# Optimization experiments

Measured on AMD Instinct MI355X. Metric: run time of the kernel, lower is better.

## Reference

```python
"""Two-layer bidirectional hybrid encoder trunk (Hymba-style parallel head groups).

Each layer, with post-LayerNorm DeepNorm residuals:
  proj = h @ W_in                                  (one combined input projection)
  columns split into: retention head group | S5 channel groups | windowed-GQA head group
  mix  = concat(retention, S5, windowed attention) @ W_out   (one output projection)
  h    = LN(alpha*h + mix)
  h    = LN(alpha*h + ExpertChoiceSwiGLU(h))
Inputs:  x (BATCH, SEQ, D_MODEL) float32 plus per-layer parameter stacks (leading dim DEPTH).
Output:  (BATCH, SEQ, D_MODEL).
"""
import math
import jax, jax.numpy as jnp
from jax import lax

D_MODEL = 1024
BATCH = 4
SEQ = 4096
DEPTH = 2

D_MIX = D_MODEL
RET_WIDTH = D_MIX // 4
SSM_WIDTH = D_MIX // 4
ATT_WIDTH = D_MIX // 2
RET_DK = 64
RET_DV = 64
RET_HEADS = RET_WIDTH // RET_DV
RET_CHUNK = 128
SSM_CPG = 16
SSM_GROUPS = SSM_WIDTH // SSM_CPG
SSM_STATE = 64
ATT_HEAD_DIM = 64
ATT_HEADS = ATT_WIDTH // ATT_HEAD_DIM
ATT_KV_HEADS = 2
ATT_GQ = ATT_HEADS // ATT_KV_HEADS
KV_WIDTH = ATT_KV_HEADS * ATT_HEAD_DIM
ATT_WINDOW = 128
ATT_BLOCK = 128
D_IN = 4 * RET_WIDTH + SSM_WIDTH + ATT_WIDTH + 2 * KV_WIDTH
N_EXPERTS = 16
EXPERT_FF = 2 * D_MODEL
EC_FACTOR = 2
DEEPNORM_ALPHA = (2.0 * DEPTH) ** 0.25
DEEPNORM_BETA = (8.0 * DEPTH) ** -0.25
LN_EPS = 1e-5
NEG_INF = -1e30


def _split_points():
    sizes = (RET_WIDTH, RET_WIDTH, RET_WIDTH, RET_WIDTH, SSM_WIDTH, ATT_WIDTH, KV_WIDTH, KV_WIDTH)
    points, acc = [], 0
    for s in sizes[:-1]:
        acc += s
        points.append(acc)
    return points


def layer_norm(x, g, b):
    xf = x.astype(jnp.float32)
    mu = jnp.mean(xf, axis=-1, keepdims=True)
    var = jnp.mean(jnp.square(xf - mu), axis=-1, keepdims=True)
    y = (xf - mu) * lax.rsqrt(var + LN_EPS) * g.astype(jnp.float32) + b.astype(jnp.float32)
    return y.astype(x.dtype)


def retention(q, k, v, g, theta):
    """Bidirectional multi-scale retention, chunkwise-recurrent form.
    out_n = sum_{m<=n} gf^(n-m) q_n.k_m v_m + sum_{m>n} gb^(m-n) q_n.k_m v_m, per head.
    q,k,v,g: (B, L, RET_WIDTH); theta: (2, RET_HEADS) decay logits (forward, backward)."""
    f32 = jnp.float32
    bsz, seq, _ = q.shape
    nc = seq // RET_CHUNK
    log_gamma = jax.nn.log_sigmoid(theta.astype(f32))
    lg_f, lg_b = log_gamma[0], log_gamma[1]
    shp = (bsz, nc, RET_CHUNK, RET_HEADS, RET_DK)
    qc = q.astype(f32).reshape(shp)
    kc = k.astype(f32).reshape(shp) * RET_DK ** -0.5
    vc = v.astype(f32).reshape(bsz, nc, RET_CHUNK, RET_HEADS, RET_DV)
    pos = jnp.arange(RET_CHUNK, dtype=f32)
    dist = pos[:, None] - pos[None, :]
    adist = jnp.abs(dist)
    dmat = jnp.where(dist >= 0, jnp.exp(lg_f[:, None, None] * adist),
                     jnp.exp(lg_b[:, None, None] * adist))
    scores = jnp.einsum('bcihd,bcjhd->bchij', qc, kc) * dmat
    inner = jnp.einsum('bchij,bcjhe->bcihe', scores, vc)
    w_f = jnp.exp(lg_f[None, :] * (RET_CHUNK - 1 - pos)[:, None])
    w_b = jnp.exp(lg_b[None, :] * pos[:, None])
    kv_f = jnp.einsum('bcjhd,bcjhe->cbhde', kc * w_f[:, :, None], vc)
    kv_b = jnp.einsum('bcjhd,bcjhe->cbhde', kc * w_b[:, :, None], vc)
    dec_f = jnp.exp(lg_f * RET_CHUNK)[None, :, None, None]
    dec_b = jnp.exp(lg_b * RET_CHUNK)[None, :, None, None]
    zero = jnp.zeros((bsz, RET_HEADS, RET_DK, RET_DV), f32)
    _, state_f = lax.scan(lambda s, kv: (dec_f * s + kv, s), zero, kv_f)
    _, state_b = lax.scan(lambda s, kv: (dec_b * s + kv, s), zero, kv_b, reverse=True)
    q_f = qc * jnp.exp(lg_f[None, :] * (pos + 1.0)[:, None])[:, :, None]
    q_b = qc * jnp.exp(lg_b[None, :] * (RET_CHUNK - pos)[:, None])[:, :, None]
    out = (inner + jnp.einsum('bcihd,cbhde->bcihe', q_f, state_f)
           + jnp.einsum('bcihd,cbhde->bcihe', q_b, state_b))
    mu = jnp.mean(out, axis=-1, keepdims=True)
    var = jnp.mean(jnp.square(out - mu), axis=-1, keepdims=True)
    out = ((out - mu) * lax.rsqrt(var + LN_EPS)).reshape(bsz, seq, RET_WIDTH)
    return (jax.nn.silu(g.astype(f32)) * out).astype(q.dtype)


def _ssm_combine(e1, e2):
    a1, b1 = e1
    a2, b2 = e2
    return a2 * a1, a2 * b1 + b2


def s5_mixer(u, lam_re, lam_im, log_step, b_re, b_im, c_re, c_im, d, w_glu, b_glu):
    """Bidirectional S5: 16-channel groups, each driving a 64-dim complex diagonal state (MIMO).
    u: (B, L, SSM_WIDTH); lam_*: (2, G, P); log_step: (2, G); b_*: (G, P, CPG);
    c_*: (2, G, CPG, P); d: (SSM_WIDTH,); w_glu: (SSM_WIDTH, SSM_WIDTH); b_glu: (SSM_WIDTH,)."""
    f32 = jnp.float32
    bsz, seq, _ = u.shape
    lam = lax.complex(lam_re.astype(f32), lam_im.astype(f32))
    step = jnp.exp(log_step.astype(f32))[..., None]
    lam_bar = jnp.exp(lam * step)
    b = lax.complex(b_re.astype(f32), b_im.astype(f32))
    b_bar = ((lam_bar - 1.0) / lam)[..., None] * b[None]
    uf = u.astype(f32)
    ug = uf.reshape(bsz, seq, SSM_GROUPS, SSM_CPG).astype(jnp.complex64)
    bu = jnp.einsum('blgc,rgpc->rblgp', ug, b_bar)
    bu = jnp.stack([bu[0], bu[1][:, ::-1]])
    a = jnp.broadcast_to(lam_bar[:, None, None], bu.shape)
    _, states = lax.associative_scan(_ssm_combine, (a, bu), axis=2)
    states = jnp.stack([states[0], states[1][:, ::-1]])
    c = lax.complex(c_re.astype(f32), c_im.astype(f32))
    y = jnp.einsum('rgcp,rblgp->blgc', c, states).real.reshape(bsz, seq, SSM_WIDTH)
    y = jax.nn.gelu(y + d.astype(f32) * uf)
    gate = jax.nn.sigmoid(y @ w_glu.astype(f32) + b_glu.astype(f32))
    return (y * gate).astype(u.dtype)


def window_sink_attention(q, k, v, sink):
    """Windowed GQA (|t-s| <= ATT_WINDOW) with ALiBi and a learned per-head sink logit,
    computed over banded blocks: each 128-query block sees its own and both neighbouring key blocks.
    q: (B, L, ATT_WIDTH); k, v: (B, L, KV_WIDTH); sink: (ATT_HEADS,)."""
    f32 = jnp.float32
    bsz, seq, _ = q.shape
    nc = seq // ATT_BLOCK
    qb = q.reshape(bsz, nc, ATT_BLOCK, ATT_KV_HEADS, ATT_GQ, ATT_HEAD_DIM) * ATT_HEAD_DIM ** -0.5
    pad = ((0, 0), (1, 1), (0, 0), (0, 0), (0, 0))
    kp = jnp.pad(k.reshape(bsz, nc, ATT_BLOCK, ATT_KV_HEADS, ATT_HEAD_DIM), pad)
    vp = jnp.pad(v.reshape(bsz, nc, ATT_BLOCK, ATT_KV_HEADS, ATT_HEAD_DIM), pad)
    kb = jnp.concatenate([kp[:, :-2], kp[:, 1:-1], kp[:, 2:]], axis=2)
    vb = jnp.concatenate([vp[:, :-2], vp[:, 1:-1], vp[:, 2:]], axis=2)
    scores = jnp.einsum('bcqkgd,bcskd->bckgqs', qb, kb).astype(f32)
    span = jnp.arange(3 * ATT_BLOCK)
    rel = span[None, :] - ATT_BLOCK - jnp.arange(ATT_BLOCK)[:, None]
    spos = jnp.arange(nc)[:, None] * ATT_BLOCK - ATT_BLOCK + span[None, :]
    valid = (jnp.abs(rel) <= ATT_WINDOW)[None] & ((spos >= 0) & (spos < seq))[:, None, :]
    slopes = jnp.exp2(-8.0 * jnp.arange(1, ATT_HEADS + 1, dtype=f32) / ATT_HEADS)
    slopes = slopes.reshape(ATT_KV_HEADS, ATT_GQ)[None, None, :, :, None, None]
    scores = scores - slopes * jnp.abs(rel).astype(f32)
    scores = jnp.where(valid[None, :, None, None], scores, NEG_INF)
    sink_f = sink.astype(f32).reshape(ATT_KV_HEADS, ATT_GQ)[None, None, :, :, None, None]
    m = jnp.maximum(jnp.max(scores, axis=-1, keepdims=True), sink_f)
    p = jnp.exp(scores - m)
    denom = jnp.sum(p, axis=-1, keepdims=True) + jnp.exp(sink_f - m)
    probs = (p / denom).astype(v.dtype)
    out = jnp.einsum('bckgqs,bcskd->bcqkgd', probs, vb)
    return out.reshape(bsz, seq, ATT_WIDTH)


def expert_choice_ffn(x, router_w, w_gate, w_up, w_down):
    """Expert-choice routed SwiGLU: per request group (batch row), each expert takes its
    top-C tokens by softmax affinity, C = EC_FACTOR * SEQ / N_EXPERTS.
    x: (B, L, D); router_w: (D, E); w_gate, w_up: (E, D, F); w_down: (E, F, D)."""
    bsz, seq, _ = x.shape
    cap = EC_FACTOR * seq // N_EXPERTS
    logits = jnp.einsum('bld,de->ble', x, router_w).astype(jnp.float32)
    aff = jax.nn.softmax(logits, axis=-1)
    gates, idx = lax.top_k(jnp.swapaxes(aff, 1, 2), cap)
    bidx = jnp.arange(bsz)[:, None, None]
    xs = x[bidx, idx]
    hdn = jax.nn.silu(jnp.einsum('becd,edf->becf', xs, w_gate)) * jnp.einsum('becd,edf->becf', xs, w_up)
    out = jnp.einsum('becf,efd->becd', hdn, w_down) * gates[..., None]
    return jnp.zeros_like(x).at[bidx, idx].add(out.astype(x.dtype))


def setup_inputs(seed: int = 0) -> dict:
    key = jax.random.key(seed)
    ks = jax.random.split(key, 26)
    f32 = jnp.float32

    def nrm(k, shape, scale):
        return scale * jax.random.normal(k, shape, f32)

    x = nrm(ks[0], (BATCH, SEQ, D_MODEL), 1.0)
    ln_in_g = 1.0 + nrm(ks[1], (D_MODEL,), 0.02)
    ln_in_b = nrm(ks[2], (D_MODEL,), 0.02)
    col_scale = jnp.concatenate([
        jnp.ones((2 * RET_WIDTH,), f32), jnp.full((RET_WIDTH,), DEEPNORM_BETA, f32),
        jnp.ones((RET_WIDTH + SSM_WIDTH + ATT_WIDTH + KV_WIDTH,), f32),
        jnp.full((KV_WIDTH,), DEEPNORM_BETA, f32)])
    w_in = nrm(ks[3], (DEPTH, D_MODEL, D_IN), D_MODEL ** -0.5) * col_scale
    p_decay = 1.0 - jnp.exp2(-5.0 - jnp.arange(RET_HEADS, dtype=f32))
    ret_theta = jnp.log(p_decay / (1.0 - p_decay))[None, None, :] + nrm(ks[4], (DEPTH, 2, RET_HEADS), 0.05)
    ssm_lambda_re = -0.5 + nrm(ks[5], (DEPTH, 2, SSM_GROUPS, SSM_STATE), 0.01)
    ssm_lambda_im = jnp.pi * jnp.arange(SSM_STATE, dtype=f32) + nrm(ks[6], (DEPTH, 2, SSM_GROUPS, SSM_STATE), 0.01)
    ssm_log_step = jax.random.uniform(ks[7], (DEPTH, 2, SSM_GROUPS), f32, math.log(1e-3), math.log(1e-1))
    ssm_b_re = nrm(ks[8], (DEPTH, SSM_GROUPS, SSM_STATE, SSM_CPG), (2.0 * SSM_CPG) ** -0.5)
    ssm_b_im = nrm(ks[9], (DEPTH, SSM_GROUPS, SSM_STATE, SSM_CPG), (2.0 * SSM_CPG) ** -0.5)
    ssm_c_re = nrm(ks[10], (DEPTH, 2, SSM_GROUPS, SSM_CPG, SSM_STATE), (4.0 * SSM_STATE) ** -0.5)
    ssm_c_im = nrm(ks[11], (DEPTH, 2, SSM_GROUPS, SSM_CPG, SSM_STATE), (4.0 * SSM_STATE) ** -0.5)
    ssm_d = nrm(ks[12], (DEPTH, SSM_WIDTH), 1.0)
    ssm_w_glu = nrm(ks[13], (DEPTH, SSM_WIDTH, SSM_WIDTH), SSM_WIDTH ** -0.5)
    ssm_b_glu = nrm(ks[14], (DEPTH, SSM_WIDTH), 0.02)
    attn_sink = nrm(ks[15], (DEPTH, ATT_HEADS), 1.0)
    w_out = nrm(ks[16], (DEPTH, D_MIX, D_MODEL), D_MIX ** -0.5 * DEEPNORM_BETA)
    ln1_g = 1.0 + nrm(ks[17], (DEPTH, D_MODEL), 0.02)
    ln1_b = nrm(ks[18], (DEPTH, D_MODEL), 0.02)
    router_w = nrm(ks[19], (DEPTH, D_MODEL, N_EXPERTS), D_MODEL ** -0.5)
    exp_w_gate = nrm(ks[20], (DEPTH, N_EXPERTS, D_MODEL, EXPERT_FF), D_MODEL ** -0.5)
    exp_w_up = nrm(ks[21], (DEPTH, N_EXPERTS, D_MODEL, EXPERT_FF), D_MODEL ** -0.5 * DEEPNORM_BETA)
    exp_w_down = nrm(ks[22], (DEPTH, N_EXPERTS, EXPERT_FF, D_MODEL), EXPERT_FF ** -0.5 * DEEPNORM_BETA)
    ln2_g = 1.0 + nrm(ks[23], (DEPTH, D_MODEL), 0.02)
    ln2_b = nrm(ks[24], (DEPTH, D_MODEL), 0.02)
    return {"x": x, "ln_in_g": ln_in_g, "ln_in_b": ln_in_b, "w_in": w_in, "ret_theta": ret_theta,
            "ssm_lambda_re": ssm_lambda_re, "ssm_lambda_im": ssm_lambda_im, "ssm_log_step": ssm_log_step,
            "ssm_b_re": ssm_b_re, "ssm_b_im": ssm_b_im, "ssm_c_re": ssm_c_re, "ssm_c_im": ssm_c_im,
            "ssm_d": ssm_d, "ssm_w_glu": ssm_w_glu, "ssm_b_glu": ssm_b_glu, "attn_sink": attn_sink,
            "w_out": w_out, "ln1_g": ln1_g, "ln1_b": ln1_b, "router_w": router_w,
            "exp_w_gate": exp_w_gate, "exp_w_up": exp_w_up, "exp_w_down": exp_w_down,
            "ln2_g": ln2_g, "ln2_b": ln2_b}


def reference(x, ln_in_g, ln_in_b, w_in, ret_theta, ssm_lambda_re, ssm_lambda_im, ssm_log_step,
              ssm_b_re, ssm_b_im, ssm_c_re, ssm_c_im, ssm_d, ssm_w_glu, ssm_b_glu, attn_sink,
              w_out, ln1_g, ln1_b, router_w, exp_w_gate, exp_w_up, exp_w_down, ln2_g, ln2_b):
    h = layer_norm(x, ln_in_g, ln_in_b)
    for l in range(DEPTH):
        proj = jnp.einsum('bld,de->ble', h, w_in[l])
        rq, rk, rv, rg, su, aq, ak, av = jnp.split(proj, _split_points(), axis=-1)
        y_ret = retention(rq, rk, rv, rg, ret_theta[l])
        y_ssm = s5_mixer(su, ssm_lambda_re[l], ssm_lambda_im[l], ssm_log_step[l], ssm_b_re[l], ssm_b_im[l],
                         ssm_c_re[l], ssm_c_im[l], ssm_d[l], ssm_w_glu[l], ssm_b_glu[l])
        y_att = window_sink_attention(aq, ak, av, attn_sink[l])
        mix = jnp.einsum('ble,ed->bld', jnp.concatenate([y_ret, y_ssm, y_att], axis=-1), w_out[l])
        h = layer_norm(DEEPNORM_ALPHA * h + mix, ln1_g[l], ln1_b[l])
        ffn = expert_choice_ffn(h, router_w[l], exp_w_gate[l], exp_w_up[l], exp_w_down[l])
        h = layer_norm(DEEPNORM_ALPHA * h + ffn, ln2_g[l], ln2_b[l])
    return h
```

## Files before the change

### kernel.hip

```cpp
#include <hip/hip_runtime.h>
#include <hip/hip_cooperative_groups.h>
#include <cstdio>
#include <cstdint>
namespace cg = cooperative_groups;
namespace pg8 {
#define PG8_LAS __attribute__((address_space(3)))
typedef unsigned short bf16_t;
typedef short bf16x8 __attribute__((ext_vector_type(8)));
typedef float f32x4 __attribute__((ext_vector_type(4)));
typedef unsigned u32x4 __attribute__((ext_vector_type(4)));
constexpr int BM = 256, BK = 64, HALF = 128, HTB = HALF * BK * 2  , STAGE_BYTES = 8 * HTB, NXCD = 8, WGM = 8;

__host__ __device__ __forceinline__ int lds_byte(int r, int c) { const int st = (r >> 4) * 2 + (c >> 5), rr = r & 15, cc = c & 31, ob = rr * 64 + cc * 2; return st * 1024 + (ob ^ (((ob >> 9) & 1) << 5)); }
__host__ __device__ __forceinline__ void stage_rc(int b, int& R, int& C) { const int st = b / 1024, sb = b % 1024, swz = sb ^ (((sb >> 9) & 1) << 5); R = (st >> 1) * 16 + swz / 64; C = (st & 1) * 32 + (swz % 64) / 2; }
__host__ __device__ __forceinline__ int perm32(int rho) { const int n = rho >> 4, i = rho & 15; return 8 * (i >> 2) + 4 * n + (i & 3); }

struct Unit { int pm, pn; };
struct Gemm { const bf16_t* A; const bf16_t* Bt; int M, N, K; };

struct StaticOrder {
    int nM, nN, nwg, G, c;
    __host__ __device__ void init(int M, int N, int G_, int c_) { nM = M / BM; nN = N / BM; nwg = nM * nN; G = G_; c = c_; }
    __host__ __device__ bool next(int i, Unit& u) const {
        const long L = (long)i * G + c; if (L >= nwg) return false;
        int wgid = (int)L; { const int q = nwg / NXCD, r = nwg % NXCD, xcd = wgid % NXCD, off = wgid / NXCD; wgid = (xcd < r ? xcd * (q + 1) : r * (q + 1) + (xcd - r) * q) + off; }
        const int nig = WGM * nN, gid = wgid / nig, fm = gid * WGM, gsz = (nM - fm) < WGM ? (nM - fm) : WGM;
        u.pm = fm + ((wgid % nig) % gsz); u.pn = (wgid % nig) / gsz; return true;
    }
    __device__ __forceinline__ void a_ready(const Unit&) const {}
    __device__ __forceinline__ void done(const Unit&) const {}
};

__device__ __forceinline__ unsigned cvt_pk_bf16(float lo, float hi) { unsigned r; asm volatile("v_cvt_pk_bf16_f32 %0, %1, %2" : "=v"(r) : "v"(lo), "v"(hi)); return r; }
typedef unsigned u32x2 __attribute__((ext_vector_type(2)));

struct GroupedOrder {
    int upe, nNe, nwg, G, c;
    __host__ __device__ void init(int nNe_, int G_, int c_) { nNe = nNe_; upe = 8 * nNe_; nwg = 16 * upe; G = G_; c = c_; }
    __host__ __device__ bool next(int i, Unit& u) const {
        const long L = (long)i * G + c; if (L >= nwg) return false;
        int wgid = (int)L; { const int q = nwg / NXCD, r = nwg % NXCD, xcd = wgid % NXCD, off = wgid / NXCD; wgid = (xcd < r ? xcd * (q + 1) : r * (q + 1) + (xcd - r) * q) + off; }
        const int e = wgid / upe, rr = wgid % upe;
        u.pm = e * 8 + (rr & 7); u.pn = e * nNe + (rr >> 3); return true;
    }
    __device__ __forceinline__ void a_ready(const Unit&) const {}
    __device__ __forceinline__ void done(const Unit&) const {}
};

struct EpiStoreBf16 {
    static constexpr bool PERM = true, AFTER_DRAIN = false;
    bf16_t* O; int ldc;
    __device__ __forceinline__ void operator()(const f32x4 (&acc)[2][2][4][2], const Unit& u, int wr, int wc, int fr, int fq) const {
        const int row0 = u.pm * BM + wr * 64 + fr, col0 = u.pn * BM + wc * 32 + 8 * fq;
#pragma unroll
        for (int ai = 0; ai < 2; ++ai)
#pragma unroll
            for (int m = 0; m < 4; ++m) { bf16_t* rowp = O + (size_t)(row0 + ai * HALF + m * 16) * ldc + col0;
#pragma unroll
                for (int bj = 0; bj < 2; ++bj) { const f32x4 v0 = acc[ai][bj][m][0], v1 = acc[ai][bj][m][1];
                    u32x4 w; w.x = cvt_pk_bf16(v0[0], v0[1]); w.y = cvt_pk_bf16(v0[2], v0[3]); w.z = cvt_pk_bf16(v1[0], v1[1]); w.w = cvt_pk_bf16(v1[2], v1[3]);
                    *(u32x4*)(rowp + bj * HALF) = w; } }
    }
};
struct EpiResF32 {
    static constexpr bool PERM = false, AFTER_DRAIN = false;
    const float* base; float* O; int ldc; float alpha;
    __device__ __forceinline__ void operator()(const f32x4 (&acc)[2][2][4][2], const Unit& u, int wr, int wc, int fr, int fq) const {
        const int row0 = u.pm * BM + wr * 64 + fr, col0 = u.pn * BM + wc * 32 + 4 * fq;
#pragma unroll
        for (int ai = 0; ai < 2; ++ai)
#pragma unroll
            for (int m = 0; m < 4; ++m) { const size_t ro = (size_t)(row0 + ai * HALF + m * 16) * ldc + col0;
#pragma unroll
                for (int bj = 0; bj < 2; ++bj)
#pragma unroll
                    for (int n = 0; n < 2; ++n) { const f32x4 b = *(const f32x4*)(base + ro + bj * HALF + 16 * n); *(f32x4*)(O + ro + bj * HALF + 16 * n) = b * alpha + acc[ai][bj][m][n]; } }
    }
};
struct EpiSwiGLU {
    static constexpr bool PERM = true, AFTER_DRAIN = false;
    bf16_t* O; int ldc; int ntn;
    __device__ __forceinline__ void operator()(const f32x4 (&acc)[2][2][4][2], const Unit& u, int wr, int wc, int fr, int fq) const {
        const int row0 = u.pm * BM + wr * 64 + fr, col0 = ((u.pn % ntn) * BM + wc * 32 + 8 * fq) >> 1;
#pragma unroll
        for (int ai = 0; ai < 2; ++ai)
#pragma unroll
            for (int m = 0; m < 4; ++m) { bf16_t* rowp = O + (size_t)(row0 + ai * HALF + m * 16) * ldc + col0;
#pragma unroll
                for (int bj = 0; bj < 2; ++bj) { const f32x4 v0 = acc[ai][bj][m][0], v1 = acc[ai][bj][m][1];
                    const float h0 = v0[0] / (1.f + __expf(-v0[0])) * v0[1], h1 = v0[2] / (1.f + __expf(-v0[2])) * v0[3];
                    const float h2 = v1[0] / (1.f + __expf(-v1[0])) * v1[1], h3 = v1[2] / (1.f + __expf(-v1[2])) * v1[3];
                    u32x2 w; w.x = cvt_pk_bf16(h0, h1); w.y = cvt_pk_bf16(h2, h3);
                    *(u32x2*)(rowp + bj * (HALF / 2)) = w; } }
    }
};
struct EpiScaleRow {
    static constexpr bool PERM = true, AFTER_DRAIN = false;
    bf16_t* O; int ldc; int ntn; const float* gate;
    __device__ __forceinline__ void operator()(const f32x4 (&acc)[2][2][4][2], const Unit& u, int wr, int wc, int fr, int fq) const {
        const int row0 = u.pm * BM + wr * 64 + fr, col0 = (u.pn % ntn) * BM + wc * 32 + 8 * fq;
#pragma unroll
        for (int ai = 0; ai < 2; ++ai)
#pragma unroll
            for (int m = 0; m < 4; ++m) { const int row = row0 + ai * HALF + m * 16; const float gsc = gate[row]; bf16_t* rowp = O + (size_t)row * ldc + col0;
#pragma unroll
                for (int bj = 0; bj < 2; ++bj) { const f32x4 v0 = acc[ai][bj][m][0] * gsc, v1 = acc[ai][bj][m][1] * gsc;
                    u32x4 w; w.x = cvt_pk_bf16(v0[0], v0[1]); w.y = cvt_pk_bf16(v0[2], v0[3]); w.z = cvt_pk_bf16(v1[0], v1[1]); w.w = cvt_pk_bf16(v1[2], v1[3]);
                    *(u32x4*)(rowp + bj * HALF) = w; } }
    }
};

template <class Epi, class Sched, bool ALIGN_EPI = false, bool SP2 = false>
__device__ __forceinline__ void gemm_phase(PG8_LAS unsigned char* lds, const Gemm g, const Sched& S, const Epi& E) {
    int tid_ = threadIdx.x; asm volatile("" : "+v"(tid_)); const int tid = tid_, wid = __builtin_amdgcn_readfirstlane(tid >> 6), lane = tid & 63, wr = wid >> 2, wc = wid & 3, fr = lane & 15, fq = lane >> 4;
    const int K = g.K, nt = K / BK;
    unsigned voffA[2], voffB[2];
#pragma unroll
    for (int i = 0; i < 2; ++i) { int R, C; stage_rc(tid * 16 + i * 8192, R, C); const int Rb = Epi::PERM ? ((R & ~31) + perm32(R & 31)) : R;
        voffA[i] = (unsigned)(R * K + C) * 2u; voffB[i] = (unsigned)(Rb * K + C) * 2u; }
    const size_t kstep = (size_t)(BK * 2);
    const size_t hstep = (size_t)HALF * K * 2;
    const size_t tstep = 2 * hstep;
    const unsigned ldsw = (unsigned)wid * 1024u;
    const int aoff = lds_byte(wr * 64 + fr, fq * 8), boff = lds_byte(wc * 32 + fr, fq * 8);
#define PG8_SA(b, h) (((b) * 2 + (h)) * HTB)
#define PG8_SB(b, h) ((4 + (b) * 2 + (h)) * HTB)
#define PG8_STAGE(bufoff, gbase, voff) do { _Pragma("unroll") for (int _i = 0; _i < 2; ++_i) \
        __builtin_amdgcn_global_load_lds((const unsigned*)((const char*)(gbase) + (voff)[_i]), (PG8_LAS unsigned*)(lds + (bufoff) + ldsw + _i * 8192), 16, 0, 0); } while (0)
#define PG8_LDA(dst, b, h) do { _Pragma("unroll") for (int m = 0; m < 4; ++m) _Pragma("unroll") for (int k = 0; k < 2; ++k) dst[m][k] = *(const PG8_LAS bf16x8*)(lds + PG8_SA(b, h) + aoff + m * 2048 + k * 1024); } while (0)
#define PG8_LDB(dst, b, h) do { _Pragma("unroll") for (int n = 0; n < 2; ++n) _Pragma("unroll") for (int k = 0; k < 2; ++k) dst[n][k] = *(const PG8_LAS bf16x8*)(lds + PG8_SB(b, h) + boff + n * 2048 + k * 1024); } while (0)
#define PG8_MMA(ai, bj, At, Bt) do { __builtin_amdgcn_s_setprio(1); _Pragma("unroll") for (int m = 0; m < 4; ++m) _Pragma("unroll") for (int n = 0; n < 2; ++n) _Pragma("unroll") for (int k = 0; k < 2; ++k) \
        acc[ai][bj][m][n] = __builtin_amdgcn_mfma_f32_16x16x32_bf16(Bt[n][k], At[m][k], acc[ai][bj][m][n], 0, 0, 0); __builtin_amdgcn_s_setprio(0); } while (0)
#define PG8_WAIT_V(n) asm volatile("s_waitcnt vmcnt(" #n ")" ::: "memory")
#define PG8_WAIT_L(n) asm volatile("s_waitcnt lgkmcnt(" #n ")" ::: "memory")
#define PG8_BAR __builtin_amdgcn_s_barrier()
#define PG8_SCHED __builtin_amdgcn_sched_barrier(0)
    Unit cur, nxt; int ui = 0;
    if (!S.next(0, cur)) return;
    f32x4 acc[2][2][4][2];
#pragma unroll
    for (int a = 0; a < 2; ++a)
#pragma unroll
        for (int b = 0; b < 2; ++b)
#pragma unroll
            for (int m = 0; m < 4; ++m)
#pragma unroll
                for (int n = 0; n < 2; ++n) acc[a][b][m][n] = (f32x4){0.f, 0.f, 0.f, 0.f};
    bf16x8 At[4][2], B0[2][2], B1[2][2];
    const char* cA = (const char*)g.A + (size_t)cur.pm * tstep; const char* cB = (const char*)g.Bt + (size_t)cur.pn * tstep;
    S.a_ready(cur);
    if constexpr (SP2) {
        PG8_STAGE(PG8_SB(0, 0), cB, voffB); PG8_STAGE(PG8_SB(0, 1), cB + hstep, voffB); PG8_STAGE(PG8_SA(0, 0), cA, voffA); PG8_STAGE(PG8_SA(0, 1), cA + hstep, voffA);
        if (wr == 1) PG8_BAR;
        PG8_WAIT_V(2); PG8_BAR;
        PG8_STAGE(PG8_SB(1, 0), cB + kstep, voffB); PG8_STAGE(PG8_SA(1, 0), cA + kstep, voffA); PG8_STAGE(PG8_SB(1, 1), cB + hstep + kstep, voffB);
        PG8_WAIT_V(6); PG8_BAR;
    } else {
        PG8_STAGE(PG8_SB(0, 0), cB, voffB); PG8_STAGE(PG8_SA(0, 0), cA, voffA); PG8_STAGE(PG8_SB(0, 1), cB + hstep, voffB); PG8_STAGE(PG8_SA(0, 1), cA + hstep, voffA);
        if (wr == 1) PG8_BAR;
        PG8_WAIT_V(4); PG8_BAR;
        PG8_STAGE(PG8_SB(1, 0), cB + kstep, voffB); PG8_STAGE(PG8_SA(1, 0), cA + kstep, voffA); PG8_STAGE(PG8_SB(1, 1), cB + hstep + kstep, voffB);
        PG8_WAIT_V(6); PG8_BAR;
    }
    for (;;) {
        const bool has_next = S.next(ui + 1, nxt);
        const char* nA = has_next ? (const char*)g.A + (size_t)nxt.pm * tstep : cA; const char* nB = has_next ? (const char*)g.Bt + (size_t)nxt.pn * tstep : cB;
        for (int t = 0; t < nt; t += 2) {
            const bool last = (t == nt - 2);
            const char* a1 = cA + (size_t)(t + 1) * kstep;
            const char* a2 = last ? nA : cA + (size_t)(t + 2) * kstep; const char* b2 = last ? nB : cB + (size_t)(t + 2) * kstep;
            const char* a3 = a2 + kstep; const char* b3 = b2 + kstep;
            if (last && has_next) S.a_ready(nxt);
            if constexpr (SP2) {
            PG8_LDB(B0, 0, 0); PG8_LDB(B1, 0, 1); PG8_SCHED; PG8_LDA(At, 0, 0); PG8_STAGE(PG8_SA(1, 1), a1 + hstep, voffA);
            PG8_WAIT_V(8); PG8_WAIT_L(0); PG8_BAR; PG8_MMA(0, 0, At, B0); PG8_MMA(0, 1, At, B1); PG8_BAR; PG8_SCHED;
            PG8_LDA(At, 0, 1); PG8_STAGE(PG8_SB(0, 0), b2, voffB); PG8_STAGE(PG8_SB(0, 1), b2 + hstep, voffB); PG8_STAGE(PG8_SA(0, 0), a2, voffA);
            PG8_WAIT_V(8); PG8_WAIT_L(0); PG8_BAR; PG8_MMA(1, 0, At, B0); PG8_MMA(1, 1, At, B1); PG8_BAR; PG8_SCHED;
            PG8_LDB(B0, 1, 0); PG8_LDB(B1, 1, 1); PG8_SCHED; PG8_LDA(At, 1, 0); PG8_STAGE(PG8_SA(0, 1), a2 + hstep, voffA);
            PG8_WAIT_V(8); PG8_WAIT_L(0); PG8_BAR; PG8_MMA(0, 0, At, B0); PG8_MMA(0, 1, At, B1); PG8_BAR; PG8_SCHED;
            PG8_LDA(At, 1, 1); PG8_STAGE(PG8_SB(1, 0), b3, voffB); PG8_STAGE(PG8_SB(1, 1), b3 + hstep, voffB); PG8_STAGE(PG8_SA(1, 0), a3, voffA);
            PG8_WAIT_V(8); PG8_WAIT_L(0); PG8_BAR; PG8_MMA(1, 0, At, B0); PG8_MMA(1, 1, At, B1); PG8_BAR; PG8_SCHED;
            } else {
            PG8_LDB(B0, 0, 0); PG8_SCHED; PG8_LDA(At, 0, 0); PG8_STAGE(PG8_SA(1, 1), a1 + hstep, voffA);
            PG8_WAIT_L(8); PG8_BAR; PG8_WAIT_L(0); PG8_MMA(0, 0, At, B0); PG8_BAR; PG8_SCHED;
            PG8_LDB(B1, 0, 1); PG8_STAGE(PG8_SB(0, 0), b2, voffB);
            PG8_BAR; PG8_WAIT_L(0); PG8_MMA(0, 1, At, B1); PG8_BAR;
            PG8_LDA(At, 0, 1); PG8_STAGE(PG8_SA(0, 0), a2, voffA);
            PG8_BAR; PG8_WAIT_L(0); PG8_MMA(1, 0, At, B0); PG8_BAR; PG8_SCHED;
            PG8_STAGE(PG8_SB(0, 1), b2 + hstep, voffB);
            PG8_WAIT_V(6); PG8_BAR; PG8_MMA(1, 1, At, B1); PG8_BAR;
            PG8_LDB(B0, 1, 0); PG8_SCHED; PG8_LDA(At, 1, 0); PG8_STAGE(PG8_SA(0, 1), a2 + hstep, voffA);
            PG8_WAIT_L(8); PG8_BAR; PG8_WAIT_L(0); PG8_MMA(0, 0, At, B0); PG8_BAR; PG8_SCHED;
            PG8_LDB(B1, 1, 1); PG8_STAGE(PG8_SB(1, 0), b3, voffB);
            PG8_BAR; PG8_WAIT_L(0); PG8_MMA(0, 1, At, B1); PG8_BAR;
            PG8_LDA(At, 1, 1); PG8_STAGE(PG8_SA(1, 0), a3, voffA);
            PG8_BAR; PG8_WAIT_L(0); PG8_MMA(1, 0, At, B0); PG8_BAR; PG8_SCHED;
            PG8_STAGE(PG8_SB(1, 1), b3 + hstep, voffB);
            PG8_WAIT_V(6); PG8_BAR; PG8_MMA(1, 1, At, B1); PG8_BAR;
            }
        }
        if constexpr (ALIGN_EPI) { if (wr == 0) PG8_BAR; }
        if constexpr (!Epi::AFTER_DRAIN) { E(acc, cur, wr, wc, fr, fq); S.done(cur); }
        if (!has_next) break;
#pragma unroll
        for (int a = 0; a < 2; ++a)
#pragma unroll
            for (int b = 0; b < 2; ++b)
#pragma unroll
                for (int m = 0; m < 4; ++m)
#pragma unroll
                    for (int n = 0; n < 2; ++n) acc[a][b][m][n] = (f32x4){0.f, 0.f, 0.f, 0.f};
        cur = nxt; cA = nA; cB = nB; ++ui;
        if constexpr (ALIGN_EPI) { if (wr == 1) PG8_BAR; }
    }
    PG8_WAIT_V(0);
    if constexpr (!ALIGN_EPI) { if (wr == 0) PG8_BAR; }
    PG8_BAR;
    if constexpr (Epi::AFTER_DRAIN) { E.fused(acc, cur, wr, wc, fr, fq, lds, wid, lane); S.done(cur); }
#undef PG8_SA
#undef PG8_SB
#undef PG8_STAGE
#undef PG8_LDA
#undef PG8_LDB
#undef PG8_MMA
#undef PG8_WAIT_V
#undef PG8_WAIT_L
#undef PG8_BAR
#undef PG8_SCHED
}
}

using pg8::bf16_t; using pg8::bf16x8; using pg8::f32x4; using pg8::u32x4; using pg8::u32x2;
#define LAS __attribute__((address_space(3)))
typedef short bf16x4 __attribute__((ext_vector_type(4)));

constexpr int NB = 4, SEQ = 4096, DM = 1024, MTOK = NB * SEQ, DIN = 2048, NE = 16, FF = 2048, CAP = 512, NROWX = NE * NB * CAP;
constexpr float ALPHA = 1.41421356237309515f, LN_EPS = 1e-5f;
constexpr int NWAVES = 8, NTHR = 512;
constexpr int LDS_BYTES = 147456;
constexpr int S5T = 32, S5NCH = SEQ / S5T;

constexpr size_t MiB = 1u << 20;
constexpr size_t WS_WIN = 0, WS_WOUT = 8 * MiB, WS_WGLU = 12 * MiB, WS_S5TAB = 13 * MiB, WS_AFFT = 14 * MiB, WS_IDX = 15 * MiB, WS_GATE = 16 * MiB, WS_SLOT = 17 * MiB, WS_BAR = 18 * MiB, WS_S5BT = 19 * MiB;
constexpr size_t WS_WGU = 32 * MiB, WS_WD = 288 * MiB, WS_H32 = 416 * MiB, WS_HBF = 480 * MiB, WS_RA = 512 * MiB  , WS_RB = 576 * MiB  ;
constexpr size_t WS_HDN = 640 * MiB, WS_KVF = 768 * MiB, WS_KVB = 776 * MiB, WS_STF = 784 * MiB, WS_STB = 792 * MiB, WS_S5E = 800 * MiB, WS_S5C = 808 * MiB, WS_END = 816 * MiB;

struct Args { const float* in[25]; float* out; unsigned char* ws; int ph_lo, ph_hi; };

typedef __bf16 bf16x2_hw __attribute__((ext_vector_type(2)));
typedef float f32x2_hw __attribute__((ext_vector_type(2)));
__device__ __forceinline__ unsigned pk2(float lo, float hi) { const f32x2_hw v = {lo, hi}; const bf16x2_hw b = __builtin_convertvector(v, bf16x2_hw); return __builtin_bit_cast(unsigned, b); }
__device__ __forceinline__ unsigned f2bf(float f) { return pk2(f, 0.f) & 0xffffu; }
__device__ __forceinline__ float bflo(unsigned w) { return __uint_as_float(w << 16); }
__device__ __forceinline__ float bfhi(unsigned w) { return __uint_as_float(w & 0xffff0000u); }
__device__ __forceinline__ f32x4 mfma16(bf16x8 a, bf16x8 b, f32x4 c) { return __builtin_amdgcn_mfma_f32_16x16x32_bf16(a, b, c, 0, 0, 0); }
__device__ __forceinline__ float wave_sum(float v) {
#pragma unroll
    for (int o = 1; o < 64; o <<= 1) v += __shfl_xor(v, o);
    return v;
}
__device__ __forceinline__ bf16x8 pack8(const f32x4& a, const f32x4& b) {
    u32x4 w; w.x = pk2(a[0], a[1]); w.y = pk2(a[2], a[3]); w.z = pk2(b[0], b[1]); w.w = pk2(b[2], b[3]);
    return __builtin_bit_cast(bf16x8, w);
}
__device__ __forceinline__ bf16x8 cat8(bf16x4 lo, bf16x4 hi) { bf16x8 r; r[0] = lo[0]; r[1] = lo[1]; r[2] = lo[2]; r[3] = lo[3]; r[4] = hi[0]; r[5] = hi[1]; r[6] = hi[2]; r[7] = hi[3]; return r; }
#define LDS_WAIT() asm volatile("s_waitcnt lgkmcnt(0)" ::: "memory")

struct ConvItem { const float* srcp; bf16_t* dstp; int N; int rstep; };
__device__ __forceinline__ ConvItem conv_decode(const Args& a, int it, int lane) {
    constexpr int I3 = 16384, I4 = 16384, I5 = 16384, I0 = 1024, I1 = 512;
    unsigned char* ws = a.ws;
    const float* src; bf16_t* dst; int K, N, rmul = 1, ro = 0, kb, nb;
    int r = it;
    if (r < I3 + I4) { const int up = r >= I3; r -= up ? I3 : 0; const int mat = r >> 9, q = r & 511; src = (up ? a.in[21] : a.in[20]) + (size_t)mat * DM * FF; dst = (bf16_t*)(ws + WS_WGU) + (size_t)mat * 2 * FF * DM; K = DM; N = FF; rmul = 2; ro = up; kb = q >> 5; nb = q & 31; }
    else { r -= I3 + I4;
        if (r < I5) { const int mat = r >> 9, q = r & 511; src = a.in[22] + (size_t)mat * FF * DM; dst = (bf16_t*)(ws + WS_WD) + (size_t)mat * DM * FF; K = FF; N = DM; kb = q >> 4; nb = q & 15; }
        else { r -= I5;
            if (r < I0) { const int mat = r >> 9, q = r & 511; src = a.in[3] + (size_t)mat * DM * DIN; dst = (bf16_t*)(ws + WS_WIN) + (size_t)mat * DIN * DM; K = DM; N = DIN; kb = q >> 5; nb = q & 31; }
            else { r -= I0;
                if (r < I1) { const int mat = r >> 8, q = r & 255; src = a.in[16] + (size_t)mat * DM * DM; dst = (bf16_t*)(ws + WS_WOUT) + (size_t)mat * DM * DM; K = DM; N = DM; kb = q >> 4; nb = q & 15; }
                else { r -= I1; const int mat = r >> 4, q = r & 15; src = a.in[13] + (size_t)mat * 65536; dst = (bf16_t*)(ws + WS_WGLU) + (size_t)mat * 65536; K = 256; N = 256; kb = q >> 2; nb = q & 3; } } } }
    ConvItem c; c.N = N;
    c.srcp = src + (size_t)(kb * 64 + (lane >> 4)) * N + nb * 64 + (lane & 15) * 4;
    c.dstp = dst + (size_t)((nb * 64) * rmul + ro) * K + kb * 64; c.rstep = rmul * K;
    return c;
}
__device__ __forceinline__ void conv_load(const ConvItem& c, f32x4 (&v)[16]) {
#pragma unroll
    for (int i = 0; i < 16; ++i) v[i] = __builtin_nontemporal_load((const f32x4*)(c.srcp + (size_t)(i * 4) * c.N));
}
__device__ __forceinline__ void conv_store(const ConvItem& c, const f32x4 (&v)[16], LAS float* scr, int lane) {
    const int r4 = lane >> 4, c4 = (lane & 15) * 4;
#pragma unroll
    for (int i = 0; i < 16; ++i) { const int kk = i * 4 + r4; *(LAS f32x4*)(scr + kk * 68 + (c4 ^ (((kk >> 3) & 7) * 4))) = v[i]; }
    LDS_WAIT();
    const int cc = lane & 7, nl = lane >> 3;
#pragma unroll
    for (int p = 0; p < 8; ++p) {
        const int n = nl + 8 * p;
        const LAS float* s = scr + (8 * cc) * 68 + (n ^ (4 * cc));
        u32x4 o; o.x = pk2(s[0], s[68]); o.y = pk2(s[2 * 68], s[3 * 68]); o.z = pk2(s[4 * 68], s[5 * 68]); o.w = pk2(s[6 * 68], s[7 * 68]);
        *(u32x4*)(c.dstp + (size_t)n * c.rstep + 8 * cc) = o;
    }
    LDS_WAIT();
}
__device__ __forceinline__ void sincos_rev(double f, double& sn, double& cs) {
    const double a = f * 6.283185307179586476925;
    const double q = rint(a * 0.636619772367581343);
    const double r = a - q * 1.570796326794896619;
    const double r2 = r * r;
    double s = -7.6471637318198164759e-13; s = s * r2 + 1.6059043836821614599e-10; s = s * r2 - 2.5052108385441718775e-8; s = s * r2 + 2.7557319223985890653e-6;
    s = s * r2 - 1.9841269841269841270e-4; s = s * r2 + 8.3333333333333333333e-3; s = s * r2 - 1.6666666666666666667e-1; s = s * r2 * r + r;
    double c = 4.7794773323873852974e-14; c = c * r2 - 1.1470745597729724714e-11; c = c * r2 + 2.0876756987868098979e-9; c = c * r2 - 2.7557319223985890653e-7;
    c = c * r2 + 2.4801587301587301587e-5; c = c * r2 - 1.3888888888888888889e-3; c = c * r2 + 4.1666666666666666667e-2; c = c * r2 - 0.5; c = c * r2 + 1.0;
    const int qi = ((int)q) & 3;
    sn = (qi == 0) ? s : (qi == 1) ? c : (qi == 2) ? -s : -c;
    cs = (qi == 0) ? c : (qi == 1) ? -s : (qi == 2) ? -c : s;
}
__device__ __forceinline__ double exp_small(double x) {
    const double y = x * (1.0 / 64.0);
    double e = 1.0 / 479001600.0;
    e = e * y + 1.0 / 39916800.0; e = e * y + 1.0 / 3628800.0; e = e * y + 1.0 / 362880.0; e = e * y + 1.0 / 40320.0; e = e * y + 1.0 / 5040.0; e = e * y + 1.0 / 720.0;
    e = e * y + 1.0 / 120.0; e = e * y + 1.0 / 24.0; e = e * y + 1.0 / 6.0; e = e * y + 0.5; e = e * y + 1.0; e = e * y + 1.0;
#pragma unroll
    for (int i = 0; i < 6; ++i) e = e * e;
    return e;
}
__device__ __forceinline__ void s5_coefs(const Args& a, int t, double& br, double& bi, double& cr, double& ci, double& tr, double& ti) {
    const int g = (t >> 6) & 15, lr = t >> 10;
    const double lre = (double)a.in[5][t], lim = (double)a.in[6][t];
    const double step = exp_small((double)a.in[7][lr * 16 + g]);
    const double ar = lre * step, th = lim * step;
    const double rev = th * 0.15915494309189533577; const double fr = rev - rint(rev);
    double sn, cs; sincos_rev(fr, sn, cs);
    const double mag = exp_small(ar);
    br = mag * cs; bi = mag * sn;
    const double nr = br - 1.0, ni = bi, den = lre * lre + lim * lim;
    cr = (nr * lre + ni * lim) / den; ci = (ni * lre - nr * lim) / den;
    const double rev2 = rev * (double)S5T; const double fr2 = rev2 - rint(rev2);
    double sn2, cs2; sincos_rev(fr2, sn2, cs2);
    const double mag2 = exp_small(ar * (double)S5T);
    tr = mag2 * cs2; ti = mag2 * sn2;
}
__device__ __forceinline__ void s5_table_entry(const Args& a, int t) {
    double br, bi, cr, ci, tr, ti; s5_coefs(a, t, br, bi, cr, ci, tr, ti);
    float* o = (float*)(a.ws + WS_S5TAB) + (size_t)t * 8;
    o[0] = (float)br; o[1] = (float)bi; o[2] = (float)cr; o[3] = (float)ci; o[4] = (float)tr; o[5] = (float)ti; o[6] = 0.f; o[7] = 0.f;
}
__device__ __forceinline__ void s5_bt_row(const Args& a, int t) {
    const int l = t >> 12, g = (t >> 8) & 15, n = t & 255, r = n >> 7, p = (n >> 1) & 63, ri = n & 1;
    double br, bi, cr, ci, tr, ti; s5_coefs(a, ((l * 2 + r) * 16 + g) * 64 + p, br, bi, cr, ci, tr, ti);
    const float crf = (float)cr, cif = (float)ci;
    const float* bre = a.in[8] + (size_t)((l * 16 + g) * 64 + p) * 16; const float* bim = a.in[9] + (size_t)((l * 16 + g) * 64 + p) * 16;
    u32x4 o[2];
#pragma unroll
    for (int h = 0; h < 2; ++h) {
        const f32x4 x0 = *(const f32x4*)(bre + 8 * h), x1 = *(const f32x4*)(bre + 8 * h + 4), y0 = *(const f32x4*)(bim + 8 * h), y1 = *(const f32x4*)(bim + 8 * h + 4);
        float v[8];
#pragma unroll
        for (int k = 0; k < 4; ++k) { v[k] = ri ? (crf * y0[k] + cif * x0[k]) : (crf * x0[k] - cif * y0[k]); v[4 + k] = ri ? (crf * y1[k] + cif * x1[k]) : (crf * x1[k] - cif * y1[k]); }
        o[h].x = pk2(v[0], v[1]); o[h].y = pk2(v[2], v[3]); o[h].z = pk2(v[4], v[5]); o[h].w = pk2(v[6], v[7]);
    }
    u32x4* dst = (u32x4*)((bf16_t*)(a.ws + WS_S5BT) + (size_t)t * 32);
    dst[0] = o[0]; dst[1] = o[1]; dst[2] = (u32x4){0u, 0u, 0u, 0u}; dst[3] = (u32x4){0u, 0u, 0u, 0u};
}
__device__ __forceinline__ void ln_rows4(f32x4 (&v)[4], const float* __restrict__ g, const float* __restrict__ bt, int lane) {
    float s = 0.f;
#pragma unroll
    for (int j = 0; j < 4; ++j) s += (v[j][0] + v[j][1]) + (v[j][2] + v[j][3]);
    const float mean = wave_sum(s) * (1.f / DM); float s2 = 0.f;
#pragma unroll
    for (int j = 0; j < 4; ++j) { v[j] = v[j] - mean; s2 += (v[j][0] * v[j][0] + v[j][1] * v[j][1]) + (v[j][2] * v[j][2] + v[j][3] * v[j][3]); }
    const float rstd = 1.f / sqrtf(wave_sum(s2) * (1.f / DM) + LN_EPS);
#pragma unroll
    for (int j = 0; j < 4; ++j) { const f32x4 gv = ((const f32x4*)g)[lane + 64 * j], bv = ((const f32x4*)bt)[lane + 64 * j]; v[j] = v[j] * rstd * gv + bv; }
}
__device__ __forceinline__ void store_row(const f32x4 (&v)[4], float* o32, bf16_t* obf, int lane) {
#pragma unroll
    for (int j = 0; j < 4; ++j) {
        if (o32) ((f32x4*)o32)[lane + 64 * j] = v[j];
        if (obf) { u32x2 w; w.x = pk2(v[j][0], v[j][1]); w.y = pk2(v[j][2], v[j][3]); ((u32x2*)obf)[lane + 64 * j] = w; }
    }
}
__device__ __forceinline__ void phase_p0(const Args& a, LAS unsigned char* lds, int tid) {
    const int lane = tid & 63, wave = tid >> 6;
    const int gw = blockIdx.x * NWAVES + wave, NGW = gridDim.x * NWAVES;
    LAS float* scr = (LAS float*)(lds + wave * 17408);
    unsigned char* ws = a.ws;
    constexpr int NIT = 16384 * 3 + 1024 + 512 + 32;
    if (gw < NIT) {
        ConvItem cur = conv_decode(a, gw, lane);
        f32x4 v[16]; conv_load(cur, v);
        for (int it = gw; it < NIT; it += NGW) {
            const bool more = (it + NGW) < NIT;
            ConvItem nxt = cur; f32x4 vn[16];
            if (more) { nxt = conv_decode(a, it + NGW, lane); conv_load(nxt, vn); }
            conv_store(cur, v, scr, lane);
            if (more) { cur = nxt;
#pragma unroll
                for (int i = 0; i < 16; ++i) v[i] = vn[i]; }
        }
    }
    for (int t = blockIdx.x * NTHR + tid; t < 4096; t += gridDim.x * NTHR) s5_table_entry(a, t);
    for (int t = blockIdx.x * NTHR + tid; t < 8192; t += gridDim.x * NTHR) s5_bt_row(a, t);
    for (int m = gw; m < MTOK; m += NGW) {
        f32x4 v[4];
#pragma unroll
        for (int j = 0; j < 4; ++j) v[j] = ((const f32x4*)(a.in[0] + (size_t)m * DM))[lane + 64 * j];
        ln_rows4(v, a.in[1], a.in[2], lane);
        store_row(v, (float*)(ws + WS_H32) + (size_t)m * DM, (bf16_t*)(ws + WS_HBF) + (size_t)m * DM, lane);
    }
}

__device__ __forceinline__ void attn_item(int item, const bf16_t* __restrict__ proj, bf16_t* __restrict__ mix, const float* __restrict__ sink_l, LAS unsigned char* lds, int tid) {
    const int kh = item & 1, c = (item >> 1) & 31, b = item >> 6;
    constexpr int VS = 408;
    LAS bf16_t* Ks = (LAS bf16_t*)lds;
    LAS bf16_t* Vt = (LAS bf16_t*)(lds + 384 * 72 * 2);
    const int lane = tid & 63, w = tid >> 6, fr = lane & 15, fq = lane >> 4;
    const int hq = kh * 4 + (w >> 1);
    const bf16_t* qbase = proj + ((size_t)b * SEQ + c * 128 + (w & 1) * 64 + fr) * DIN + 1280 + hq * 64 + fq * 8;
    bf16x8 qn0 = *(const bf16x8*)qbase, qn1 = *(const bf16x8*)(qbase + 32);
#pragma unroll
    for (int i = 0; i < 6; ++i) {
        const int id = tid + NTHR * i, key = id >> 3, ch = id & 7;
        const int s = (c - 1) * 128 + key; const bool ok = (s >= 0) && (s < SEQ);
        u32x4 kv = {0u, 0u, 0u, 0u}, vv = {0u, 0u, 0u, 0u};
        if (ok) { const bf16_t* rowp = proj + (size_t)(b * SEQ + s) * DIN; kv = *(const u32x4*)(rowp + 1792 + kh * 64 + ch * 8); vv = *(const u32x4*)(rowp + 1920 + kh * 64 + ch * 8); }
        *(LAS u32x4*)(Ks + key * 72 + ch * 8) = kv;
        LAS bf16_t* vp = Vt + (ch * 8) * VS + key;
        vp[0 * VS] = (bf16_t)(vv.x & 0xffffu); vp[1 * VS] = (bf16_t)(vv.x >> 16); vp[2 * VS] = (bf16_t)(vv.y & 0xffffu); vp[3 * VS] = (bf16_t)(vv.y >> 16);
        vp[4 * VS] = (bf16_t)(vv.z & 0xffffu); vp[5 * VS] = (bf16_t)(vv.z >> 16); vp[6 * VS] = (bf16_t)(vv.w & 0xffffu); vp[7 * VS] = (bf16_t)(vv.w >> 16);
    }
    if (tid < 128) { const int d = tid >> 1, hh = tid & 1; *(LAS u32x4*)(Vt + d * VS + 384 + hh * 8) = (u32x4){0u, 0u, 0u, 0u}; }
    __syncthreads();
    const float slope = exp2f(-(float)(hq + 1));
    const float sinkv = sink_l[hq];
    const bool lo_ok = (c >= 1), hi_ok = (c <= 30);
    float plo[4], phi[4];
#pragma unroll
    for (int j = 0; j < 4; ++j) { plo[j] = (fq * 4 + j >= fr) ? 0.f : -1e30f; phi[j] = (fq * 4 + j <= fr) ? 0.f : -1e30f; }
#pragma unroll 1
    for (int qi = 0; qi < 4; ++qi) {
        const int qt = (w & 1) * 4 + qi;
        const size_t tok = (size_t)b * SEQ + c * 128 + qt * 16 + fr;
        const bf16x8 qa0 = qn0, qa1 = qn1;
        float slope_l = slope; asm volatile("" : "+v"(slope_l));
        float sd[4];
#pragma unroll
        for (int j = 0; j < 4; ++j) sd[j] = slope_l * (float)(fq * 4 + j - fr);
        if (qi < 3) { const bf16_t* qp = qbase + (size_t)(qi + 1) * 16 * DIN; qn0 = *(const bf16x8*)qp; qn1 = *(const bf16x8*)(qp + 32); }
        f32x4 s[18];
        float mx = sinkv;
        const LAS bf16_t* kbase = Ks + (qt * 16 + fr) * 72 + fq * 8;
        const LAS bf16_t* vbase = Vt + fr * VS + qt * 16 + fq * 4;
#pragma unroll
        for (int i = 0; i < 17; ++i) {
            const int kt = qt + i;
            const LAS bf16_t* kp = kbase + i * (16 * 72);
            f32x4 acc = {0.f, 0.f, 0.f, 0.f};
            acc = mfma16(*(const LAS bf16x8*)kp, qa0, acc); acc = mfma16(*(const LAS bf16x8*)(kp + 32), qa1, acc);
            const float pblk = ((kt < 8) ? lo_ok : ((kt >= 16) ? hi_ok : true)) ? 0.f : -1e30f;
            const float base = slope_l * (float)(16 * i - 128);
#pragma unroll
            for (int j = 0; j < 4; ++j) {
                float t = (i < 8) ? (base + sd[j]) : ((i > 8) ? -(base + sd[j]) : -fabsf(sd[j]));
                if (i == 0) t += plo[j];
                if (i == 16) t += phi[j];
                const float v = fmaf(acc[j], 0.125f, t + pblk);
                acc[j] = v; mx = fmaxf(mx, v);
            }
            s[i] = acc;
        }
        mx = fmaxf(mx, __shfl_xor(mx, 16)); mx = fmaxf(mx, __shfl_xor(mx, 32));
        float sum = 0.f;
#pragma unroll
        for (int i = 0; i < 17; ++i)
#pragma unroll
            for (int j = 0; j < 4; ++j) { const float p = __expf(s[i][j] - mx); s[i][j] = p; sum += p; }
        s[17] = (f32x4){0.f, 0.f, 0.f, 0.f};
        sum += __shfl_xor(sum, 16); sum += __shfl_xor(sum, 32);
        const float inv = 1.f / (sum + __expf(sinkv - mx));
        f32x4 o[4];
#pragma unroll
        for (int dt = 0; dt < 4; ++dt) o[dt] = (f32x4){0.f, 0.f, 0.f, 0.f};
#pragma unroll
        for (int kk = 0; kk < 9; ++kk) {
            const bf16x8 pb = pack8(s[2 * kk], s[2 * kk + 1]);
#pragma unroll
            for (int dt = 0; dt < 4; ++dt) {
                const LAS bf16_t* vp = vbase + dt * (16 * VS) + kk * 32;
                o[dt] = mfma16(cat8(*(const LAS bf16x4*)vp, *(const LAS bf16x4*)(vp + 16)), pb, o[dt]);
            }
        }
        bf16_t* op = mix + tok * DM + 512 + hq * 64 + fq * 4;
#pragma unroll
        for (int dt = 0; dt < 4; ++dt) { u32x2 wv; wv.x = pk2(o[dt][0] * inv, o[dt][1] * inv); wv.y = pk2(o[dt][2] * inv, o[dt][3] * inv); *(u32x2*)(op + dt * 16) = wv; }
    }
    __syncthreads();
}

__device__ __forceinline__ float log_sigmoid(float t) { return -log1pf(__expf(-t)); }
__device__ __forceinline__ void retkv_item(int item, const bf16_t* __restrict__ proj, float* __restrict__ kvf, float* __restrict__ kvb, const float* __restrict__ theta, LAS unsigned char* lds, int tid) {
    const int h = item & 3, c = (item >> 2) & 31, b = item >> 7;
    const float lgf = log_sigmoid(theta[h]), lgb = log_sigmoid(theta[4 + h]);
    LAS bf16_t* KTf = (LAS bf16_t*)lds; LAS bf16_t* KTb = KTf + 64 * 136; LAS bf16_t* VT = KTb + 64 * 136;
#pragma unroll
    for (int i = 0; i < 2; ++i) {
        const int id = tid + NTHR * i, j = id >> 3, ch = id & 7;
        const bf16_t* rowp = proj + (size_t)(b * SEQ + c * 128 + j) * DIN;
        const u32x4 kr = *(const u32x4*)(rowp + 256 + h * 64 + ch * 8), vr = *(const u32x4*)(rowp + 512 + h * 64 + ch * 8);
        const float wf = __expf(lgf * (float)(127 - j)) * 0.125f, wb = __expf(lgb * (float)j) * 0.125f;
        const int o = (ch * 8) * 136 + j;
        KTf[o + 0 * 136] = (bf16_t)f2bf(bflo(kr.x) * wf); KTf[o + 1 * 136] = (bf16_t)f2bf(bfhi(kr.x) * wf); KTf[o + 2 * 136] = (bf16_t)f2bf(bflo(kr.y) * wf); KTf[o + 3 * 136] = (bf16_t)f2bf(bfhi(kr.y) * wf);
        KTf[o + 4 * 136] = (bf16_t)f2bf(bflo(kr.z) * wf); KTf[o + 5 * 136] = (bf16_t)f2bf(bfhi(kr.z) * wf); KTf[o + 6 * 136] = (bf16_t)f2bf(bflo(kr.w) * wf); KTf[o + 7 * 136] = (bf16_t)f2bf(bfhi(kr.w) * wf);
        KTb[o + 0 * 136] = (bf16_t)f2bf(bflo(kr.x) * wb); KTb[o + 1 * 136] = (bf16_t)f2bf(bfhi(kr.x) * wb); KTb[o + 2 * 136] = (bf16_t)f2bf(bflo(kr.y) * wb); KTb[o + 3 * 136] = (bf16_t)f2bf(bfhi(kr.y) * wb);
        KTb[o + 4 * 136] = (bf16_t)f2bf(bflo(kr.z) * wb); KTb[o + 5 * 136] = (bf16_t)f2bf(bfhi(kr.z) * wb); KTb[o + 6 * 136] = (bf16_t)f2bf(bflo(kr.w) * wb); KTb[o + 7 * 136] = (bf16_t)f2bf(bfhi(kr.w) * wb);
        VT[o + 0 * 136] = (bf16_t)(vr.x & 0xffffu); VT[o + 1 * 136] = (bf16_t)(vr.x >> 16); VT[o + 2 * 136] = (bf16_t)(vr.y & 0xffffu); VT[o + 3 * 136] = (bf16_t)(vr.y >> 16);
        VT[o + 4 * 136] = (bf16_t)(vr.z & 0xffffu); VT[o + 5 * 136] = (bf16_t)(vr.z >> 16); VT[o + 6 * 136] = (bf16_t)(vr.w & 0xffffu); VT[o + 7 * 136] = (bf16_t)(vr.w >> 16);
    }
    __syncthreads();
    const int lane = tid & 63, w = tid >> 6, fr = lane & 15, fq = lane >> 4;
    const size_t obase = (size_t)((b * 32 + c) * 4 + h) * 4096;
#pragma unroll
    for (int i = 0; i < 4; ++i) {
        const int job = w * 4 + i, dirb = job >> 4, et = (job >> 2) & 3, dt = job & 3;
        const LAS bf16_t* ap = VT + (et * 16 + fr) * 136 + fq * 8;
        const LAS bf16_t* bp = (dirb ? KTb : KTf) + (dt * 16 + fr) * 136 + fq * 8;
        f32x4 acc = {0.f, 0.f, 0.f, 0.f};
#pragma unroll
        for (int ks = 0; ks < 4; ++ks) acc = mfma16(*(const LAS bf16x8*)(ap + ks * 32), *(const LAS bf16x8*)(bp + ks * 32), acc);
        float* op = (dirb ? kvb : kvf) + obase + (et * 16 + fq * 4) * 64 + dt * 16 + fr;
        op[0] = acc[0]; op[64] = acc[1]; op[128] = acc[2]; op[192] = acc[3];
    }
    __syncthreads();
}
__device__ __forceinline__ void retout_item(int item, const bf16_t* __restrict__ proj, const float* __restrict__ stf, const float* __restrict__ stb, bf16_t* __restrict__ mix, const float* __restrict__ theta, LAS unsigned char* lds, int tid) {
    const int h = item & 3, c = (item >> 2) & 31, b = item >> 7;
    const float lgf = log_sigmoid(theta[h]), lgb = log_sigmoid(theta[4 + h]);
    LAS bf16_t* Qs = (LAS bf16_t*)lds; LAS bf16_t* Ks = Qs + 128 * 72; LAS bf16_t* VT = Ks + 128 * 72; LAS bf16_t* SFt = VT + 64 * 136; LAS bf16_t* SBt = SFt + 64 * 72;
#pragma unroll
    for (int i = 0; i < 2; ++i) {
        const int id = tid + NTHR * i, j = id >> 3, ch = id & 7;
        const bf16_t* rowp = proj + (size_t)(b * SEQ + c * 128 + j) * DIN;
        const u32x4 qr = *(const u32x4*)(rowp + h * 64 + ch * 8), kr = *(const u32x4*)(rowp + 256 + h * 64 + ch * 8), vr = *(const u32x4*)(rowp + 512 + h * 64 + ch * 8);
        *(LAS u32x4*)(Qs + j * 72 + ch * 8) = qr; *(LAS u32x4*)(Ks + j * 72 + ch * 8) = kr;
        const int o = (ch * 8) * 136 + j;
        VT[o + 0 * 136] = (bf16_t)(vr.x & 0xffffu); VT[o + 1 * 136] = (bf16_t)(vr.x >> 16); VT[o + 2 * 136] = (bf16_t)(vr.y & 0xffffu); VT[o + 3 * 136] = (bf16_t)(vr.y >> 16);
        VT[o + 4 * 136] = (bf16_t)(vr.z & 0xffffu); VT[o + 5 * 136] = (bf16_t)(vr.z >> 16); VT[o + 6 * 136] = (bf16_t)(vr.w & 0xffffu); VT[o + 7 * 136] = (bf16_t)(vr.w >> 16);
    }
    const size_t sbase = (size_t)((b * 32 + c) * 4 + h) * 4096;
#pragma unroll
    for (int i = 0; i < 8; ++i) { const int id = tid + NTHR * i, e = id >> 6, d = id & 63; SFt[e * 72 + d] = (bf16_t)f2bf(stf[sbase + id]); SBt[e * 72 + d] = (bf16_t)f2bf(stb[sbase + id]); }
    __syncthreads();
    const int lane = tid & 63, it = tid >> 6, fr = lane & 15, fq = lane >> 4;
    const int ipos = it * 16 + fr;
    const LAS bf16_t* qp = Qs + ipos * 72 + fq * 8;
    const bf16x8 qb0 = *(const LAS bf16x8*)qp, qb1 = *(const LAS bf16x8*)(qp + 32);
    f32x4 st[8];
#pragma unroll
    for (int jt = 0; jt < 8; ++jt) {
        const LAS bf16_t* kp = Ks + (jt * 16 + fr) * 72 + fq * 8;
        f32x4 acc = {0.f, 0.f, 0.f, 0.f};
        acc = mfma16(*(const LAS bf16x8*)kp, qb0, acc); acc = mfma16(*(const LAS bf16x8*)(kp + 32), qb1, acc);
#pragma unroll
        for (int jj = 0; jj < 4; ++jj) { const int dij = ipos - (jt * 16 + fq * 4 + jj); const float dec = dij >= 0 ? __expf(lgf * (float)dij) : __expf(lgb * (float)(-dij)); acc[jj] *= 0.125f * dec; }
        st[jt] = acc;
    }
    f32x4 o[4], ff[4], fb[4];
#pragma unroll
    for (int et = 0; et < 4; ++et) { o[et] = (f32x4){0.f, 0.f, 0.f, 0.f}; ff[et] = o[et]; fb[et] = o[et]; }
#pragma unroll
    for (int kk = 0; kk < 4; ++kk) {
        const bf16x8 pb = pack8(st[2 * kk], st[2 * kk + 1]);
#pragma unroll
        for (int et = 0; et < 4; ++et) { const LAS bf16_t* vp = VT + (et * 16 + fr) * 136 + kk * 32 + fq * 4; o[et] = mfma16(cat8(*(const LAS bf16x4*)vp, *(const LAS bf16x4*)(vp + 16)), pb, o[et]); }
    }
#pragma unroll
    for (int et = 0; et < 4; ++et) {
        const LAS bf16_t* fp = SFt + (et * 16 + fr) * 72 + fq * 8; const LAS bf16_t* bp = SBt + (et * 16 + fr) * 72 + fq * 8;
        ff[et] = mfma16(*(const LAS bf16x8*)fp, qb0, ff[et]); ff[et] = mfma16(*(const LAS bf16x8*)(fp + 32), qb1, ff[et]);
        fb[et] = mfma16(*(const LAS bf16x8*)bp, qb0, fb[et]); fb[et] = mfma16(*(const LAS bf16x8*)(bp + 32), qb1, fb[et]);
    }
    const float cf = __expf(lgf * (float)(ipos + 1)), cb = __expf(lgb * (float)(128 - ipos));
    float s = 0.f;
#pragma unroll
    for (int et = 0; et < 4; ++et) { o[et] = o[et] + ff[et] * cf + fb[et] * cb; s += (o[et][0] + o[et][1]) + (o[et][2] + o[et][3]); }
    s += __shfl_xor(s, 16); s += __shfl_xor(s, 32);
    const float mean = s * (1.f / 64.f); float s2 = 0.f;
#pragma unroll
    for (int et = 0; et < 4; ++et) { o[et] = o[et] - mean; s2 += (o[et][0] * o[et][0] + o[et][1] * o[et][1]) + (o[et][2] * o[et][2] + o[et][3] * o[et][3]); }
    s2 += __shfl_xor(s2, 16); s2 += __shfl_xor(s2, 32);
    const float rstd = 1.f / sqrtf(s2 * (1.f / 64.f) + LN_EPS);
    const size_t tok = (size_t)b * SEQ + c * 128 + ipos;
    const bf16_t* gp = proj + tok * DIN + 768 + h * 64 + fq * 4;
    bf16_t* op = mix + tok * DM + h * 64 + fq * 4;
#pragma unroll
    for (int et = 0; et < 4; ++et) {
        const u32x2 gr = *(const u32x2*)(gp + et * 16);
        const float g0 = bflo(gr.x), g1 = bfhi(gr.x), g2 = bflo(gr.y), g3 = bfhi(gr.y);
        const float y0 = o[et][0] * rstd * (g0 / (1.f + __expf(-g0))), y1 = o[et][1] * rstd * (g1 / (1.f + __expf(-g1)));
        const float y2 = o[et][2] * rstd * (g2 / (1.f + __expf(-g2))), y3 = o[et][3] * rstd * (g3 / (1.f + __expf(-g3)));
        u32x2 wv; wv.x = pk2(y0, y1); wv.y = pk2(y2, y3); *(u32x2*)(op + et * 16) = wv;
    }
    __syncthreads();
}

__device__ __forceinline__ void s5_load_u(const bf16_t* __restrict__ proj, int b, int ch, LAS bf16_t* U, int tid) {
#pragma unroll
    for (int i = 0; i < 2; ++i) { const int id = tid + NTHR * i, s = id >> 5, c8 = id & 31;
        *(LAS u32x4*)(U + s * 256 + c8 * 8) = *(const u32x4*)(proj + (size_t)(b * SEQ + ch * S5T + s) * DIN + 1024 + c8 * 8); }
}
__device__ __forceinline__ void s5_bu_tiles(const LAS bf16_t* U, const bf16_t* __restrict__ BT  , LAS bf16_t* X, int XS, int qd, int w, int fr, int fq) {
    const int wg = w >> 1, mt = w & 1, g = qd * 4 + wg;
    bf16x8 uf = {0, 0, 0, 0, 0, 0, 0, 0};
    if (fq < 2) uf = *(const LAS bf16x8*)(U + (mt * 16 + fr) * 256 + g * 16 + fq * 8);
    const bf16_t* btp = BT + (size_t)(g * 256 + fr) * 32 + fq * 8;
    LAS bf16_t* xp = X + (mt * 16 + fr) * XS + wg * 256 + fq * 4;
#pragma unroll 4
    for (int nt = 0; nt < 16; ++nt) {
        const bf16x8 bf = *(const bf16x8*)(btp + nt * 16 * 32);
        f32x4 acc = {0.f, 0.f, 0.f, 0.f};
        acc = mfma16(bf, uf, acc);
        u32x2 wv; wv.x = pk2(acc[0], acc[1]); wv.y = pk2(acc[2], acc[3]);
        *(LAS u32x2*)(xp + nt * 16) = wv;
    }
}

__device__ __forceinline__ void s5e_item(int item, const bf16_t* __restrict__ proj, const float* __restrict__ tab  , const bf16_t* __restrict__ BT,
                                         float* __restrict__ E, LAS unsigned char* lds, int tid) {
    const int ch = item & (S5NCH - 1), b = item / S5NCH;
    constexpr int XS = 1032;
    LAS bf16_t* U = (LAS bf16_t*)lds;
    LAS bf16_t* X = (LAS bf16_t*)(lds + 16384);
    s5_load_u(proj, b, ch, U, tid);
    __syncthreads();
    const int gl = tid >> 7, r = (tid >> 6) & 1, p = tid & 63;
    const int lane = tid & 63, w = tid >> 6, fr = lane & 15, fq = lane >> 4;
    for (int qd = 0; qd < 4; ++qd) {
        s5_bu_tiles(U, BT, X, XS, qd, w, fr, fq);
        __syncthreads();
        const int g = qd * 4 + gl;
        const f32x4 t0 = *(const f32x4*)(tab + (size_t)((r * 16 + g) * 64 + p) * 8); const float lr_ = t0[0], li_ = t0[1];
        float xr = 0.f, xi = 0.f;
        const LAS bf16_t* xq = X + gl * 256 + r * 128 + p * 2;
#pragma unroll 8
        for (int s = 0; s < S5T; ++s) {
            const int si = r ? (S5T - 1 - s) : s;
            const unsigned wv = *(const LAS unsigned*)(xq + si * XS);
            const float nr = fmaf(lr_, xr, fmaf(-li_, xi, bflo(wv))), ni = fmaf(lr_, xi, fmaf(li_, xr, bfhi(wv)));
            xr = nr; xi = ni;
        }
        float2 ev; ev.x = xr; ev.y = xi;
        ((float2*)E)[(size_t)(((b * S5NCH + ch) * 16 + g) * 2 + r) * 64 + p] = ev;
        __syncthreads();
    }
}
__device__ __forceinline__ void s5out_item(int item, const bf16_t* __restrict__ proj, const float* __restrict__ tab, const bf16_t* __restrict__ BT,
                                           const float* __restrict__ cre  , const float* __restrict__ cim, const float* __restrict__ dvec, const bf16_t* __restrict__ wgluT, const float* __restrict__ bglu,
                                           const float* __restrict__ CIN, bf16_t* __restrict__ mix, LAS unsigned char* lds, int tid) {
    const int ch = item & (S5NCH - 1), b = item / S5NCH;
    constexpr int XS = 1032, CS = 264, YS = 264;
    LAS bf16_t* U = (LAS bf16_t*)lds;
    LAS bf16_t* X = (LAS bf16_t*)(lds + 16384);
    LAS bf16_t* Ct = (LAS bf16_t*)(lds + 16384 + 66048);
    LAS bf16_t* Y = (LAS bf16_t*)(lds + 16384 + 66048 + 33792);
    s5_load_u(proj, b, ch, U, tid);
    const int gl = tid >> 7, r = (tid >> 6) & 1, p = tid & 63;
    const int lane = tid & 63, w = tid >> 6, fr = lane & 15, fq = lane >> 4;
    for (int qd = 0; qd < 4; ++qd) {
        __syncthreads();
#pragma unroll
        for (int i = 0; i < 16; ++i) { const int id = tid + NTHR * i, pp = id & 63, cc = (id >> 6) & 15, gg = (id >> 10) & 3, rr = id >> 12;
            const size_t ci = (size_t)((rr * 16 + qd * 4 + gg) * 16 + cc) * 64 + pp;
            *(LAS unsigned*)(Ct + (gg * 16 + cc) * CS + rr * 128 + pp * 2) = pk2(cre[ci], -cim[ci]); }
        s5_bu_tiles(U, BT, X, XS, qd, w, fr, fq);
        __syncthreads();
        const int g = qd * 4 + gl;
        {
            const f32x4 t0 = *(const f32x4*)(tab + (size_t)((r * 16 + g) * 64 + p) * 8); const float lr_ = t0[0], li_ = t0[1];
            const float2 cin = ((const float2*)CIN)[(size_t)(((b * S5NCH + ch) * 16 + g) * 2 + r) * 64 + p];
            float xr = cin.x, xi = cin.y;
            LAS bf16_t* xq = X + gl * 256 + r * 128 + p * 2;
#pragma unroll 8
            for (int s = 0; s < S5T; ++s) {
                const int si = r ? (S5T - 1 - s) : s;
                const unsigned wv = *(const LAS unsigned*)(xq + si * XS);
                const float nr = fmaf(lr_, xr, fmaf(-li_, xi, bflo(wv))), ni = fmaf(lr_, xi, fmaf(li_, xr, bfhi(wv)));
                xr = nr; xi = ni;
                *(LAS unsigned*)(xq + si * XS) = pk2(xr, xi);
            }
        }
        __syncthreads();
        {
            const int wg = w >> 1, mt = w & 1, gq = qd * 4 + wg;
            const LAS bf16_t* ap = X + (mt * 16 + fr) * XS + wg * 256 + fq * 8;
            const LAS bf16_t* bp = Ct + (wg * 16 + fr) * CS + fq * 8;
            f32x4 acc = {0.f, 0.f, 0.f, 0.f};
#pragma unroll
            for (int ks = 0; ks < 8; ++ks) acc = mfma16(*(const LAS bf16x8*)(ap + ks * 32), *(const LAS bf16x8*)(bp + ks * 32), acc);
            const int chn = gq * 16 + fr; const float dv = dvec[chn];
#pragma unroll
            for (int jj = 0; jj < 4; ++jj) { const int s = mt * 16 + fq * 4 + jj;
                const float uu = __uint_as_float(((unsigned)U[s * 256 + chn]) << 16);
                const float yv = acc[jj] + dv * uu;
                const float t = 0.7978845608028654f * (yv + 0.044715f * yv * yv * yv);
                const float gel = yv * (1.f - 1.f / (1.f + __expf(2.f * t)));
                Y[s * YS + chn] = (bf16_t)f2bf(gel); }
        }
    }
    __syncthreads();
    {
        const int mt = w & 1;
        bf16x8 af[8];
#pragma unroll
        for (int ks = 0; ks < 8; ++ks) af[ks] = *(const LAS bf16x8*)(Y + (mt * 16 + fr) * YS + ks * 32 + fq * 8);
#pragma unroll
        for (int i = 0; i < 4; ++i) {
            const int nt = (w >> 1) * 4 + i, n = nt * 16 + fr;
            const bf16_t* bp = wgluT + (size_t)n * 256 + fq * 8;
            f32x4 acc = {0.f, 0.f, 0.f, 0.f};
#pragma unroll
            for (int ks = 0; ks < 8; ++ks) acc = mfma16(af[ks], *(const bf16x8*)(bp + ks * 32), acc);
            const float bg = bglu[n];
#pragma unroll
            for (int jj = 0; jj < 4; ++jj) { const int s = mt * 16 + fq * 4 + jj;
                const float yv = __uint_as_float(((unsigned)Y[s * YS + n]) << 16);
                const float outv = yv / (1.f + __expf(-(acc[jj] + bg)));
                mix[(size_t)(b * SEQ + ch * S5T + s) * DM + 256 + n] = (bf16_t)f2bf(outv); }
        }
    }
    __syncthreads();
}

__device__ __forceinline__ void phase_scan(const Args& a, int l, int tid) {
    unsigned char* ws = a.ws;
    const int lane = tid & 63, wave = tid >> 6;
    {
        const float* tab = (const float*)(ws + WS_S5TAB) + (size_t)l * 2048 * 8;
        const float2* __restrict__ E = (const float2*)(ws + WS_S5E); float2* __restrict__ C = (float2*)(ws + WS_S5C);
        for (int wv = blockIdx.x; wv < 128; wv += gridDim.x) if (wave == 0) {
            const int p = lane, r = wv & 1, g = (wv >> 1) & 15, b = wv >> 5;
            const float* tp = tab + (size_t)((r * 16 + g) * 64 + p) * 8;
            const float tr = tp[4], ti = tp[5];
            float xr = 0.f, xi = 0.f;
            for (int k0 = 0; k0 < S5NCH; k0 += 32) {
                float2 e[32];
#pragma unroll
                for (int k = 0; k < 32; ++k) { const int ch = r ? (S5NCH - 1 - (k0 + k)) : (k0 + k); e[k] = E[(size_t)(((b * S5NCH + ch) * 16 + g) * 2 + r) * 64 + p]; }
#pragma unroll
                for (int k = 0; k < 32; ++k) { const int ch = r ? (S5NCH - 1 - (k0 + k)) : (k0 + k);
                    float2 cv; cv.x = xr; cv.y = xi; C[(size_t)(((b * S5NCH + ch) * 16 + g) * 2 + r) * 64 + p] = cv;
                    const float nr = fmaf(tr, xr, fmaf(-ti, xi, e[k].x)), ni = fmaf(tr, xi, fmaf(ti, xr, e[k].y));
                    xr = nr; xi = ni; }
            }
        }
    }
    {
        const float* theta = a.in[4] + l * 8;
        const float* __restrict__ kvf = (const float*)(ws + WS_KVF); const float* __restrict__ kvb = (const float*)(ws + WS_KVB);
        float* __restrict__ stf = (float*)(ws + WS_STF); float* __restrict__ stb = (float*)(ws + WS_STB);
        for (int gid = blockIdx.x * NTHR + tid; gid < 131072; gid += gridDim.x * NTHR) {
            const int el = gid & 4095, dir = (gid >> 12) & 1, h = (gid >> 13) & 3, b = gid >> 15;
            const float dec = __expf(log_sigmoid(theta[dir * 4 + h]) * 128.f);
            const float* __restrict__ kv = dir ? kvb : kvf; float* __restrict__ st = dir ? stb : stf;
            float s = 0.f;
            for (int c0 = 0; c0 < 32; c0 += 16) {
                float kk[16];
#pragma unroll
                for (int k = 0; k < 16; ++k) { const int c = dir ? (31 - (c0 + k)) : (c0 + k); kk[k] = kv[(size_t)((b * 32 + c) * 4 + h) * 4096 + el]; }
#pragma unroll
                for (int k = 0; k < 16; ++k) { const int c = dir ? (31 - (c0 + k)) : (c0 + k); st[(size_t)((b * 32 + c) * 4 + h) * 4096 + el] = s; s = fmaf(dec, s, kk[k]); }
            }
        }
    }
}

__device__ __forceinline__ void phase_ln1_router(const Args& a, int l, LAS unsigned char* lds, int tid) {
    unsigned char* ws = a.ws;
    const int lane = tid & 63, wave = tid >> 6;
    LAS float* rwT = (LAS float*)lds;
    const float* rw = a.in[19] + (size_t)l * DM * NE;
    for (int i = tid; i < DM * NE; i += NTHR) rwT[(i & 15) * DM + (i >> 4)] = rw[i];
    __syncthreads();
    const float* pre = (const float*)(ws + WS_RA);
    float* afft = (float*)(ws + WS_AFFT);
    const int gw = blockIdx.x * NWAVES + wave, NGW = gridDim.x * NWAVES;
    const bool b5 = (lane & 32) != 0, b4 = (lane & 16) != 0, b3 = (lane & 8) != 0, b2 = (lane & 4) != 0;
    f32x4 vn[4];
    if (gw < MTOK) {
#pragma unroll
        for (int j = 0; j < 4; ++j) vn[j] = ((const f32x4*)(pre + (size_t)gw * DM))[lane + 64 * j];
    }
    for (int m = gw; m < MTOK; m += NGW) {
        f32x4 v[4];
#pragma unroll
        for (int j = 0; j < 4; ++j) v[j] = vn[j];
        if (m + NGW < MTOK) {
#pragma unroll
            for (int j = 0; j < 4; ++j) vn[j] = ((const f32x4*)(pre + (size_t)(m + NGW) * DM))[lane + 64 * j];
        }
        ln_rows4(v, a.in[17] + l * DM, a.in[18] + l * DM, lane);
        store_row(v, (float*)(ws + WS_H32) + (size_t)m * DM, (bf16_t*)(ws + WS_HBF) + (size_t)m * DM, lane);
        float sp[16];
#pragma unroll
        for (int eg = 0; eg < 4; ++eg) {
#pragma unroll
            for (int ee = 0; ee < 4; ++ee) { const int e = eg * 4 + ee; float s = 0.f;
#pragma unroll
                for (int j = 0; j < 4; ++j) { const f32x4 wv = *(const LAS f32x4*)(rwT + e * DM + 256 * j + 4 * lane); s += (v[j][0] * wv[0] + v[j][1] * wv[1]) + (v[j][2] * wv[2] + v[j][3] * wv[3]); }
                sp[e] = s; }
            asm volatile("" ::: "memory");
        }
        float t8[8], t4[4], t2[2];
#pragma unroll
        for (int i = 0; i < 8; ++i) { const float snd = b5 ? sp[i] : sp[i + 8], kp = b5 ? sp[i + 8] : sp[i]; t8[i] = kp + __shfl_xor(snd, 32); }
#pragma unroll
        for (int i = 0; i < 4; ++i) { const float snd = b4 ? t8[i] : t8[i + 4], kp = b4 ? t8[i + 4] : t8[i]; t4[i] = kp + __shfl_xor(snd, 16); }
#pragma unroll
        for (int i = 0; i < 2; ++i) { const float snd = b3 ? t4[i] : t4[i + 2], kp = b3 ? t4[i + 2] : t4[i]; t2[i] = kp + __shfl_xor(snd, 8); }
        float lgt; { const float snd = b2 ? t2[0] : t2[1], kp = b2 ? t2[1] : t2[0]; lgt = kp + __shfl_xor(snd, 4); }
        lgt += __shfl_xor(lgt, 1); lgt += __shfl_xor(lgt, 2);
        float mx = lgt;
#pragma unroll
        for (int o = 4; o < 64; o <<= 1) mx = fmaxf(mx, __shfl_xor(mx, o));
        const float ex = expf(lgt - mx);
        float sum = ex;
#pragma unroll
        for (int o = 4; o < 64; o <<= 1) sum += __shfl_xor(sum, o);
        const int b = m / SEQ, t = m % SEQ;
        if ((lane & 3) == 0) afft[(size_t)(b * NE + (lane >> 2)) * SEQ + t] = ex / sum;
    }
    __syncthreads();
}

__device__ __forceinline__ void select_item(int item, const Args& a, LAS unsigned char* lds, int tid) {
    unsigned char* ws = a.ws;
    const int q = item & 3, e = (item >> 2) & 15, b = item >> 6;
    const int lane = tid & 63, wave = tid >> 6;
    LAS unsigned* red = (LAS unsigned*)lds;
    LAS int* sel = (LAS int*)(lds + 1024);
    const float* av = (const float*)(ws + WS_AFFT) + (size_t)(b * NE + e) * SEQ + tid * 8;
    const f32x4 va = *(const f32x4*)av, vb = *(const f32x4*)(av + 4);
    unsigned v[8] = {__float_as_uint(va[0]), __float_as_uint(va[1]), __float_as_uint(va[2]), __float_as_uint(va[3]), __float_as_uint(vb[0]), __float_as_uint(vb[1]), __float_as_uint(vb[2]), __float_as_uint(vb[3])};
    unsigned x = 0u;
    for (int bit = 30; bit >= 0; --bit) {
        const unsigned cand = x | (1u << bit);
        unsigned cnt = 0u;
#pragma unroll
        for (int j = 0; j < 8; ++j) cnt += (unsigned)__popcll(__ballot(v[j] >= cand));
        LAS unsigned* rb = red + (bit & 1) * 8;
        if (lane == 0) rb[wave] = cnt;
        __syncthreads();
        unsigned tot = 0u;
#pragma unroll
        for (int k = 0; k < 8; ++k) tot += rb[k];
        if (tot >= (unsigned)CAP) x = cand;
    }
    unsigned mycnt = 0u;
#pragma unroll
    for (int j = 0; j < 8; ++j) mycnt += (v[j] > x ? 1u : 0u) + (v[j] == x ? 0x10000u : 0u);
    unsigned inc = mycnt;
#pragma unroll
    for (int o = 1; o < 64; o <<= 1) { const unsigned t = __shfl_up(inc, o); if (lane >= o) inc += t; }
    LAS unsigned* wsum = red + 64;
    __syncthreads();
    if (lane == 63) wsum[wave] = inc;
    __syncthreads();
    unsigned wpre = 0u, total = 0u;
#pragma unroll
    for (int k = 0; k < 8; ++k) { const unsigned t = wsum[k]; if (k < wave) wpre += t; total += t; }
    const unsigned excl = wpre + inc - mycnt;
    unsigned gtb = excl & 0xffffu, eqb = excl >> 16;
    const unsigned need = (unsigned)CAP - (total & 0xffffu);
    const int rowbase = (e * NB + b) * CAP;
    int* idx = (int*)(ws + WS_IDX); float* gate = (float*)(ws + WS_GATE); int* slotmap = (int*)(ws + WS_SLOT);
    const bool own_tok = ((tid >> 7) == q);
#pragma unroll
    for (int j = 0; j < 8; ++j) {
        const bool isgt = v[j] > x, iseq = v[j] == x;
        const bool issel = isgt || (iseq && eqb < need);
        const unsigned slot = gtb + (eqb < need ? eqb : need);
        const int tok = b * SEQ + tid * 8 + j;
        if (issel && (int)(slot >> 7) == q) { idx[rowbase + slot] = tok; gate[rowbase + slot] = __uint_as_float(v[j]); sel[slot & 127] = tok; }
        if (own_tok) slotmap[(size_t)tok * NE + e] = issel ? (int)(rowbase + slot) : -1;
        gtb += isgt ? 1u : 0u; eqb += iseq ? 1u : 0u;
    }
    __syncthreads();
    const bf16_t* hbf = (const bf16_t*)(ws + WS_HBF); bf16_t* xs = (bf16_t*)(ws + WS_RA);
#pragma unroll
    for (int hb = 0; hb < 2; ++hb) {
        u32x4 d0[8], d1[8];
#pragma unroll
        for (int i = 0; i < 8; ++i) { const int tok = sel[wave + 8 * (hb * 8 + i)]; const u32x4* src = (const u32x4*)(hbf + (size_t)tok * DM); d0[i] = src[lane]; d1[i] = src[lane + 64]; }
#pragma unroll
        for (int i = 0; i < 8; ++i) { u32x4* dst = (u32x4*)(xs + (size_t)(rowbase + q * 128 + wave + 8 * (hb * 8 + i)) * DM); dst[lane] = d0[i]; dst[lane + 64] = d1[i]; }
    }
    __syncthreads();
}

__device__ __forceinline__ void phase_ln2(const Args& a, int l, int tid) {
    unsigned char* ws = a.ws;
    const int lane = tid & 63, wave = tid >> 6;
    const int gw = blockIdx.x * NWAVES + wave, NGW = gridDim.x * NWAVES;
    const float* h32 = (const float*)(ws + WS_H32); const int* slotmap = (const int*)(ws + WS_SLOT); const bf16_t* contrib = (const bf16_t*)(ws + WS_RB);
    const bool last = (l == 1);
    f32x4 vn[4]; int slot_n = -1;
    if (gw < MTOK) {
#pragma unroll
        for (int j = 0; j < 4; ++j) vn[j] = ((const f32x4*)(h32 + (size_t)gw * DM))[lane + 64 * j];
        slot_n = slotmap[(size_t)gw * NE + (lane & 15)];
    }
    for (int m = gw; m < MTOK; m += NGW) {
        f32x4 v[4];
#pragma unroll
        for (int j = 0; j < 4; ++j) v[j] = vn[j] * ALPHA;
        const int myslot = slot_n;
        unsigned bal = (unsigned)(__ballot(myslot >= 0) & 0xffffull);
        int r0 = -1, r1 = -1, r2 = -1, r3 = -1;
        if (bal) { r0 = __shfl(myslot, __builtin_ctz(bal)); bal &= bal - 1; }
        if (bal) { r1 = __shfl(myslot, __builtin_ctz(bal)); bal &= bal - 1; }
        if (bal) { r2 = __shfl(myslot, __builtin_ctz(bal)); bal &= bal - 1; }
        if (bal) { r3 = __shfl(myslot, __builtin_ctz(bal)); bal &= bal - 1; }
        u32x2 c0[4], c1[4], c2[4], c3[4];
#pragma unroll
        for (int j = 0; j < 4; ++j) { c0[j] = (u32x2){0u, 0u}; c1[j] = c0[j]; c2[j] = c0[j]; c3[j] = c0[j]; }
        if (r0 >= 0) {
#pragma unroll
            for (int j = 0; j < 4; ++j) c0[j] = ((const u32x2*)(contrib + (size_t)r0 * DM))[lane + 64 * j]; }
        if (r1 >= 0) {
#pragma unroll
            for (int j = 0; j < 4; ++j) c1[j] = ((const u32x2*)(contrib + (size_t)r1 * DM))[lane + 64 * j]; }
        if (r2 >= 0) {
#pragma unroll
            for (int j = 0; j < 4; ++j) c2[j] = ((const u32x2*)(contrib + (size_t)r2 * DM))[lane + 64 * j]; }
        if (r3 >= 0) {
#pragma unroll
            for (int j = 0; j < 4; ++j) c3[j] = ((const u32x2*)(contrib + (size_t)r3 * DM))[lane + 64 * j]; }
        if (m + NGW < MTOK) {
#pragma unroll
            for (int j = 0; j < 4; ++j) vn[j] = ((const f32x4*)(h32 + (size_t)(m + NGW) * DM))[lane + 64 * j];
            slot_n = slotmap[(size_t)(m + NGW) * NE + (lane & 15)];
        }
#pragma unroll
        for (int j = 0; j < 4; ++j) {
            v[j][0] += bflo(c0[j].x); v[j][1] += bfhi(c0[j].x); v[j][2] += bflo(c0[j].y); v[j][3] += bfhi(c0[j].y);
            v[j][0] += bflo(c1[j].x); v[j][1] += bfhi(c1[j].x); v[j][2] += bflo(c1[j].y); v[j][3] += bfhi(c1[j].y);
            v[j][0] += bflo(c2[j].x); v[j][1] += bfhi(c2[j].x); v[j][2] += bflo(c2[j].y); v[j][3] += bfhi(c2[j].y);
            v[j][0] += bflo(c3[j].x); v[j][1] += bfhi(c3[j].x); v[j][2] += bflo(c3[j].y); v[j][3] += bfhi(c3[j].y);
        }
        while (bal) {
            const int row = __shfl(myslot, __builtin_ctz(bal)); bal &= bal - 1;
            const u32x2* cr = (const u32x2*)(contrib + (size_t)row * DM);
#pragma unroll
            for (int j = 0; j < 4; ++j) { const u32x2 wv = cr[lane + 64 * j]; v[j][0] += bflo(wv.x); v[j][1] += bfhi(wv.x); v[j][2] += bflo(wv.y); v[j][3] += bfhi(wv.y); }
        }
        ln_rows4(v, a.in[23] + l * DM, a.in[24] + l * DM, lane);
        if (last) store_row(v, a.out + (size_t)m * DM, nullptr, lane);
        else store_row(v, (float*)(ws + WS_H32) + (size_t)m * DM, (bf16_t*)(ws + WS_HBF) + (size_t)m * DM, lane);
    }
}

typedef __attribute__((address_space(1))) unsigned gu32;
#define RLX_AGENT __ATOMIC_RELAXED, __HIP_MEMORY_SCOPE_AGENT
#define XB_TMO      128
#define XB_XCNT(j)  (256  + 64 * (j))
#define XB_XSUB(j)  (1280 + 64 * (j))
#define XB_XGEN(j)  (2304 + 64 * (j))
#define XB_TOP      3328
#define XB_TOPGEN   3392
#define XCD_BAR_WORDS 3456
#define XB_SPIN_CAP (1u << 18)

__device__ __forceinline__ unsigned xb_ld(unsigned* p)              { return __hip_atomic_load(p, __ATOMIC_RELAXED, __HIP_MEMORY_SCOPE_AGENT); }
__device__ __forceinline__ unsigned xb_add(unsigned* p, unsigned v) { return __hip_atomic_fetch_add(p, v, __ATOMIC_RELAXED, __HIP_MEMORY_SCOPE_AGENT); }
__device__ __forceinline__ unsigned xb_xcc_id() { return (unsigned)__builtin_amdgcn_s_getreg((3 << 11) | 20) & 0xFu; }
#define XB_SPIN(cond, bar) do { unsigned _sp = 0; while (cond) { __builtin_amdgcn_s_sleep(1); \
    if ((++_sp & 255u) == 0u) { if (xb_ld(&(bar)[XB_TMO])) break; if (_sp > XB_SPIN_CAP) { atomicAdd(&(bar)[XB_TMO], 1u); break; } } } } while (0)

struct XcdBarrier {
    unsigned* bar; unsigned x;
    volatile LAS unsigned* st;
};

__device__ __forceinline__ XcdBarrier xcd_barrier_post(unsigned* bar, volatile LAS unsigned* st) {
    XcdBarrier b; b.bar = bar; b.x = xb_xcc_id(); b.st = st;
    if (threadIdx.x == 0) (void)xb_add(&bar[XB_XCNT(b.x)], 1u);
    return b;
}
__device__ __forceinline__ void xcd_barrier_complete(unsigned* bar, unsigned x, unsigned& nloc, unsigned& nx) {
    const unsigned G = gridDim.x * gridDim.y * gridDim.z;
    unsigned sum, cnt, mine, sp = 0u;
    for (;;) {
        sum = 0u; cnt = 0u; mine = 0u;
#pragma unroll
        for (unsigned j = 0; j < 16; ++j) { const unsigned c = xb_ld(&bar[XB_XCNT(j)]); sum += c; cnt += (c > 0u) ? 1u : 0u; mine = (j == x) ? c : mine; }
        if (sum == G) break;
        __builtin_amdgcn_s_sleep(1);
        if ((++sp & 255u) == 0u) { if (xb_ld(&bar[XB_TMO])) break; if (sp > XB_SPIN_CAP) { atomicAdd(&bar[XB_TMO], 1u); break; } }
    }
    nloc = mine > 0u ? mine : 1u; nx = cnt > 0u ? cnt : 1u;
}

__device__ __forceinline__ void xcd_barrier(const XcdBarrier& b) {
    asm volatile("s_waitcnt vmcnt(0)" ::: "memory");
    __syncthreads();
    if (threadIdx.x == 0) {
        unsigned* bar = b.bar;
        __builtin_amdgcn_s_waitcnt(0);
        unsigned nloc = b.st[0], nx = b.st[1];
        if (nloc == 0u) { xcd_barrier_complete(bar, b.x, nloc, nx); b.st[0] = nloc; b.st[1] = nx; }
        const unsigned old = xb_add(&bar[XB_XSUB(b.x)], 1u);
        const unsigned gen = old / nloc;
        if (old + 1u == (gen + 1u) * nloc) {
            __builtin_amdgcn_fence(__ATOMIC_RELEASE, "agent");
            asm volatile("s_waitcnt vmcnt(0)" ::: "memory");
            const unsigned og = xb_add(&bar[XB_TOP], 1u);
            const unsigned tg = og / nx;
            if (og + 1u == (tg + 1u) * nx) xb_add(&bar[XB_TOPGEN], 1u);
            else XB_SPIN(xb_ld(&bar[XB_TOPGEN]) == tg, bar);
            __builtin_amdgcn_fence(__ATOMIC_ACQUIRE, "agent");
            xb_add(&bar[XB_XGEN(b.x)], 1u);
            asm volatile("s_waitcnt vmcnt(0)" ::: "memory");
        } else {
            XB_SPIN(xb_ld(&bar[XB_XGEN(b.x)]) == gen, bar);
            __builtin_amdgcn_fence(__ATOMIC_ACQUIRE, "agent");
            asm volatile("s_waitcnt vmcnt(0)" ::: "memory");
        }
    }
    __syncthreads();
}

constexpr int NPHASES = 21;
#ifndef REP_MASK
#define REP_MASK 0
#endif
template <int L, int K>
__device__ __forceinline__ void run_phase(const Args& a, LAS unsigned char* lds, int tid) {
    unsigned char* ws = a.ws;
    constexpr int l = L;
    bf16_t* proj = (bf16_t*)(ws + WS_RA); bf16_t* mix = (bf16_t*)(ws + WS_RB);
    if constexpr (K == 0) {
        pg8::Gemm g{(const bf16_t*)(ws + WS_HBF), (const bf16_t*)(ws + WS_WIN) + (size_t)l * DIN * DM, MTOK, DIN, DM};
        pg8::StaticOrder S; S.init(MTOK, DIN, (int)gridDim.x, (int)blockIdx.x);
        pg8::EpiStoreBf16 E{proj, DIN};
        pg8::gemm_phase<pg8::EpiStoreBf16, pg8::StaticOrder, true, true>(lds, g, S, E);
    } else if constexpr (K == 1) {
        const float* tab = (const float*)(ws + WS_S5TAB) + (size_t)l * 2048 * 8;
        constexpr int XB = ((REP_MASK >> 11) & 1) ? 512 : ((REP_MASK >> 12) & 1) ? 256 : ((REP_MASK >> 13) & 1) ? 512 : 0, XOFF = ((REP_MASK >> 11) & 1) ? 0 : ((REP_MASK >> 12) & 1) ? 512 : 768;
        for (int it0 = blockIdx.x; it0 < 1280 + XB; it0 += gridDim.x) {
            const int it = it0 < 1280 ? it0 : it0 - 1280 + XOFF;
            if (it < 512) s5e_item(it, proj, tab, (const bf16_t*)(ws + WS_S5BT) + (size_t)l * 4096 * 32, (float*)(ws + WS_S5E), lds, tid);
            else if (it < 768) attn_item(it - 512, proj, mix, a.in[15] + l * 8, lds, tid);
            else retkv_item(it - 768, proj, (float*)(ws + WS_KVF), (float*)(ws + WS_KVB), a.in[4] + l * 8, lds, tid);
        }
    } else if constexpr (K == 2) {
        phase_scan(a, l, tid);
    } else if constexpr (K == 3) {
        const float* tab = (const float*)(ws + WS_S5TAB) + (size_t)l * 2048 * 8;
        constexpr int XD = ((REP_MASK >> 14) & 3) ? 512 : 0, XOFD = ((REP_MASK >> 14) & 1) ? 0 : 512;
        for (int it0 = blockIdx.x; it0 < 1024 + XD; it0 += gridDim.x) {
            const int it = it0 < 1024 ? it0 : it0 - 1024 + XOFD;
            if (it < 512) s5out_item(it, proj, tab, (const bf16_t*)(ws + WS_S5BT) + (size_t)l * 4096 * 32, a.in[10] + (size_t)l * 32768, a.in[11] + (size_t)l * 32768, a.in[12] + l * 256,
                                     (const bf16_t*)(ws + WS_WGLU) + (size_t)l * 65536, a.in[14] + l * 256, (const float*)(ws + WS_S5C), mix, lds, tid);
            else retout_item(it - 512, proj, (const float*)(ws + WS_STF), (const float*)(ws + WS_STB), mix, a.in[4] + l * 8, lds, tid);
        }
    } else if constexpr (K == 4) {
        pg8::Gemm g{mix, (const bf16_t*)(ws + WS_WOUT) + (size_t)l * DM * DM, MTOK, DM, DM};
        pg8::StaticOrder S; S.init(MTOK, DM, (int)gridDim.x, (int)blockIdx.x);
        pg8::EpiResF32 E{(const float*)(ws + WS_H32), (float*)(ws + WS_RA), DM, ALPHA};
        pg8::gemm_phase<pg8::EpiResF32, pg8::StaticOrder, true, true>(lds, g, S, E);
    } else if constexpr (K == 5) {
        phase_ln1_router(a, l, lds, tid);
    } else if constexpr (K == 6) {
        for (int it = blockIdx.x; it < 256; it += gridDim.x) select_item(it, a, lds, tid);
    } else if constexpr (K == 7) {
        pg8::Gemm g{(const bf16_t*)(ws + WS_RA), (const bf16_t*)(ws + WS_WGU) + (size_t)l * NE * 2 * FF * DM, NROWX, NE * 2 * FF, DM};
        pg8::GroupedOrder S; S.init(16, (int)gridDim.x, (int)blockIdx.x);
        pg8::EpiSwiGLU E{(bf16_t*)(ws + WS_HDN), FF, 16};
        pg8::gemm_phase<pg8::EpiSwiGLU, pg8::GroupedOrder, true, true>(lds, g, S, E);
    } else if constexpr (K == 8) {
        pg8::Gemm g{(const bf16_t*)(ws + WS_HDN), (const bf16_t*)(ws + WS_WD) + (size_t)l * NE * DM * FF, NROWX, NE * DM, FF};
        pg8::GroupedOrder S; S.init(4, (int)gridDim.x, (int)blockIdx.x);
        pg8::EpiScaleRow E{(bf16_t*)(ws + WS_RB), DM, 4, (const float*)(ws + WS_GATE)};
        pg8::gemm_phase<pg8::EpiScaleRow, pg8::GroupedOrder, true, true>(lds, g, S, E);
    } else {
        phase_ln2(a, l, tid);
    }
}
__global__ void __launch_bounds__(NTHR, 2) fwd_kernel(Args a) {
    extern __shared__ __attribute__((aligned(16))) unsigned char lds_raw[];
    LAS unsigned char* lds = (LAS unsigned char*)lds_raw;
    cg::grid_group grid = cg::this_grid();
    const int lo = a.ph_lo, hi = a.ph_hi;
    volatile LAS unsigned* bst = (volatile LAS unsigned*)(lds + LDS_BYTES - 64);
    if (threadIdx.x < 16) bst[threadIdx.x] = 0u;
    __syncthreads();
    XcdBarrier bar = xcd_barrier_post((unsigned*)(a.ws + WS_BAR), bst);
    if (hi > 1000) grid.sync();
#define PH_BEGIN(ph) if (lo <= (ph) && (ph) < hi) { int tid = threadIdx.x; asm volatile("" : "+v"(tid));
#define PH_END(ph) if ((ph) + 1 < hi) xcd_barrier(bar); }
    PH_BEGIN(0) for (int rep = 0; rep <= ((REP_MASK >> 10) & 1); ++rep) phase_p0(a, lds, tid); PH_END(0)
#define LAYER(L) \
    PH_BEGIN(1 + 10 * L + 0) for (int rep = 0; rep <= ((REP_MASK >> 0) & 1); ++rep) run_phase<L, 0>(a, lds, tid); PH_END(1 + 10 * L + 0) \
    PH_BEGIN(1 + 10 * L + 1) for (int rep = 0; rep <= ((REP_MASK >> 1) & 1); ++rep) run_phase<L, 1>(a, lds, tid); PH_END(1 + 10 * L + 1) \
    PH_BEGIN(1 + 10 * L + 2) for (int rep = 0; rep <= ((REP_MASK >> 2) & 1); ++rep) run_phase<L, 2>(a, lds, tid); PH_END(1 + 10 * L + 2) \
    PH_BEGIN(1 + 10 * L + 3) for (int rep = 0; rep <= ((REP_MASK >> 3) & 1); ++rep) run_phase<L, 3>(a, lds, tid); PH_END(1 + 10 * L + 3) \
    PH_BEGIN(1 + 10 * L + 4) for (int rep = 0; rep <= ((REP_MASK >> 4) & 1); ++rep) run_phase<L, 4>(a, lds, tid); PH_END(1 + 10 * L + 4) \
    PH_BEGIN(1 + 10 * L + 5) for (int rep = 0; rep <= ((REP_MASK >> 5) & 1); ++rep) run_phase<L, 5>(a, lds, tid); PH_END(1 + 10 * L + 5) \
    PH_BEGIN(1 + 10 * L + 6) for (int rep = 0; rep <= ((REP_MASK >> 6) & 1); ++rep) run_phase<L, 6>(a, lds, tid); PH_END(1 + 10 * L + 6) \
    PH_BEGIN(1 + 10 * L + 7) for (int rep = 0; rep <= ((REP_MASK >> 7) & 1); ++rep) run_phase<L, 7>(a, lds, tid); PH_END(1 + 10 * L + 7) \
    PH_BEGIN(1 + 10 * L + 8) for (int rep = 0; rep <= ((REP_MASK >> 8) & 1); ++rep) run_phase<L, 8>(a, lds, tid); PH_END(1 + 10 * L + 8) \
    PH_BEGIN(1 + 10 * L + 9) for (int rep = 0; rep <= ((REP_MASK >> 9) & 1); ++rep) run_phase<L, 9>(a, lds, tid); PH_END(1 + 10 * L + 9)
    LAYER(0)
    LAYER(1)
#undef LAYER
#undef PH_BEGIN
#undef PH_END
}

#ifndef ONE_LAUNCH
#define ONE_LAUNCH 1
#endif
extern "C" void kernel_launch(void* const* d_in, const int* in_sizes, int n_in, void* d_out, int out_size, void* d_ws, size_t ws_size, hipStream_t stream) {
    static int grid = 0;
    if (grid == 0) {
        if (n_in != 25 || ws_size < WS_END) { fprintf(stderr, "kernel_launch: unexpected problem (n_in %d, ws %zu)\n", n_in, ws_size); grid = -1; return; }
        int dev = 0, cus = 0, per_cu = 0;
        (void)hipGetDevice(&dev);
        (void)hipDeviceGetAttribute(&cus, hipDeviceAttributeMultiprocessorCount, dev);
        if (hipFuncSetAttribute((const void*)fwd_kernel, hipFuncAttributeMaxDynamicSharedMemorySize, LDS_BYTES) != hipSuccess) { fprintf(stderr, "kernel_launch: hipFuncSetAttribute failed\n"); grid = -1; return; }
        if (hipOccupancyMaxActiveBlocksPerMultiprocessor(&per_cu, (const void*)fwd_kernel, NTHR, LDS_BYTES) != hipSuccess || per_cu < 1) { fprintf(stderr, "kernel_launch: occupancy query says %d\n", per_cu); per_cu = 1; }
        (void)hipGetLastError();
        if (cus <= 0) cus = 256;
        grid = cus * per_cu;
    }
    if (grid < 0) return;
    Args a{};
    for (int i = 0; i < 25; ++i) a.in[i] = (const float*)d_in[i];
    a.out = (float*)d_out; a.ws = (unsigned char*)d_ws;
#if ONE_LAUNCH
    if (hipMemsetAsync((char*)d_ws + WS_BAR, 0, 16384, stream) != hipSuccess) { fprintf(stderr, "kernel_launch: memset failed\n"); return; }
    a.ph_lo = 0; a.ph_hi = NPHASES;
    void* args[] = {&a};
    hipError_t e = hipLaunchCooperativeKernel((const void*)fwd_kernel, dim3(grid), dim3(NTHR), args, LDS_BYTES, stream);
    if (e != hipSuccess) fprintf(stderr, "kernel_launch: cooperative launch failed: %s (grid %d)\n", hipGetErrorString(e), grid);
#else
    for (int ph = 0; ph < NPHASES; ++ph) {
        a.ph_lo = ph; a.ph_hi = ph + 1;
        hipLaunchKernelGGL(fwd_kernel, dim3(grid), dim3(NTHR), LDS_BYTES, stream, a);
    }
#endif
}
```

Before: 2.031 ms.

## Drop fp32 residual copy, precompute S5 C table, register-cache S5 operands

The fp32 hidden-state copy is removed. Residual epilogues and LN2 now read the bf16 hidden state, which cuts global traffic but lowers residual precision. The S5 output C matrix is precomputed once into a packed bf16 workspace table and loaded into registers instead of being rebuilt in LDS every chunk. B tiles and recurrence inputs are also preloaded into registers, the SwiGLU division is replaced with a fast reciprocal, and the S5 epilogue stores are vectorized. The phase-9 rep loop condition is also changed.

```diff
diff --git a/kernel.hip b/kernel.hip
--- a/kernel.hip
+++ b/kernel.hip
@@ -64,7 +64,7 @@
 };
 struct EpiResF32 {
     static constexpr bool PERM = false, AFTER_DRAIN = false;
-    const float* base; float* O; int ldc; float alpha;
+    const bf16_t* base; float* O; int ldc; float alpha;
     __device__ __forceinline__ void operator()(const f32x4 (&acc)[2][2][4][2], const Unit& u, int wr, int wc, int fr, int fq) const {
         const int row0 = u.pm * BM + wr * 64 + fr, col0 = u.pn * BM + wc * 32 + 4 * fq;
 #pragma unroll
@@ -74,7 +74,9 @@
 #pragma unroll
                 for (int bj = 0; bj < 2; ++bj)
 #pragma unroll
-                    for (int n = 0; n < 2; ++n) { const f32x4 b = *(const f32x4*)(base + ro + bj * HALF + 16 * n); *(f32x4*)(O + ro + bj * HALF + 16 * n) = b * alpha + acc[ai][bj][m][n]; } }
+                    for (int n = 0; n < 2; ++n) { const u32x2 bw = *(const u32x2*)(base + ro + bj * HALF + 16 * n);
+                        f32x4 b; b[0] = __uint_as_float(bw.x << 16); b[1] = __uint_as_float(bw.x & 0xffff0000u); b[2] = __uint_as_float(bw.y << 16); b[3] = __uint_as_float(bw.y & 0xffff0000u);
+                        *(f32x4*)(O + ro + bj * HALF + 16 * n) = b * alpha + acc[ai][bj][m][n]; } }
     }
 };
 struct EpiSwiGLU {
@@ -88,8 +90,8 @@
             for (int m = 0; m < 4; ++m) { bf16_t* rowp = O + (size_t)(row0 + ai * HALF + m * 16) * ldc + col0;
 #pragma unroll
                 for (int bj = 0; bj < 2; ++bj) { const f32x4 v0 = acc[ai][bj][m][0], v1 = acc[ai][bj][m][1];
-                    const float h0 = v0[0] / (1.f + __expf(-v0[0])) * v0[1], h1 = v0[2] / (1.f + __expf(-v0[2])) * v0[3];
-                    const float h2 = v1[0] / (1.f + __expf(-v1[0])) * v1[1], h3 = v1[2] / (1.f + __expf(-v1[2])) * v1[3];
+                    const float h0 = v0[0] * v0[1] * __builtin_amdgcn_rcpf(1.f + __expf(-v0[0])), h1 = v0[2] * v0[3] * __builtin_amdgcn_rcpf(1.f + __expf(-v0[2]));
+                    const float h2 = v1[0] * v1[1] * __builtin_amdgcn_rcpf(1.f + __expf(-v1[0])), h3 = v1[2] * v1[3] * __builtin_amdgcn_rcpf(1.f + __expf(-v1[2]));
                     u32x2 w; w.x = cvt_pk_bf16(h0, h1); w.y = cvt_pk_bf16(h2, h3);
                     *(u32x2*)(rowp + bj * (HALF / 2)) = w; } }
     }
@@ -241,7 +243,7 @@
 constexpr int S5T = 32, S5NCH = SEQ / S5T;
 
 constexpr size_t MiB = 1u << 20;
-constexpr size_t WS_WIN = 0, WS_WOUT = 8 * MiB, WS_WGLU = 12 * MiB, WS_S5TAB = 13 * MiB, WS_AFFT = 14 * MiB, WS_IDX = 15 * MiB, WS_GATE = 16 * MiB, WS_SLOT = 17 * MiB, WS_BAR = 18 * MiB, WS_S5BT = 19 * MiB;
+constexpr size_t WS_WIN = 0, WS_WOUT = 8 * MiB, WS_WGLU = 12 * MiB, WS_S5TAB = 13 * MiB, WS_AFFT = 14 * MiB, WS_IDX = 15 * MiB, WS_GATE = 16 * MiB, WS_SLOT = 17 * MiB, WS_BAR = 18 * MiB, WS_S5BT = 19 * MiB, WS_S5CT = 20 * MiB;
 constexpr size_t WS_WGU = 32 * MiB, WS_WD = 288 * MiB, WS_H32 = 416 * MiB, WS_HBF = 480 * MiB, WS_RA = 512 * MiB  , WS_RB = 576 * MiB  ;
 constexpr size_t WS_HDN = 640 * MiB, WS_KVF = 768 * MiB, WS_KVB = 776 * MiB, WS_STF = 784 * MiB, WS_STB = 792 * MiB, WS_S5E = 800 * MiB, WS_S5C = 808 * MiB, WS_END = 816 * MiB;
 
@@ -364,6 +366,11 @@
     u32x4* dst = (u32x4*)((bf16_t*)(a.ws + WS_S5BT) + (size_t)t * 32);
     dst[0] = o[0]; dst[1] = o[1]; dst[2] = (u32x4){0u, 0u, 0u, 0u}; dst[3] = (u32x4){0u, 0u, 0u, 0u};
 }
+__device__ __forceinline__ void s5_ct_entry(const Args& a, int t) {
+    const int p = t & 63, r = (t >> 6) & 1, c = (t >> 7) & 15, g = (t >> 11) & 15, l = t >> 15;
+    const size_t ci = (size_t)(((l * 2 + r) * 16 + g) * 16 + c) * 64 + p;
+    ((unsigned*)(a.ws + WS_S5CT))[t] = pk2(a.in[10][ci], -a.in[11][ci]);
+}
 __device__ __forceinline__ void ln_rows4(f32x4 (&v)[4], const float* __restrict__ g, const float* __restrict__ bt, int lane) {
     float s = 0.f;
 #pragma unroll
@@ -403,12 +410,13 @@
     }
     for (int t = blockIdx.x * NTHR + tid; t < 4096; t += gridDim.x * NTHR) s5_table_entry(a, t);
     for (int t = blockIdx.x * NTHR + tid; t < 8192; t += gridDim.x * NTHR) s5_bt_row(a, t);
+    for (int t = blockIdx.x * NTHR + tid; t < 65536; t += gridDim.x * NTHR) s5_ct_entry(a, t);
     for (int m = gw; m < MTOK; m += NGW) {
         f32x4 v[4];
 #pragma unroll
         for (int j = 0; j < 4; ++j) v[j] = ((const f32x4*)(a.in[0] + (size_t)m * DM))[lane + 64 * j];
         ln_rows4(v, a.in[1], a.in[2], lane);
-        store_row(v, (float*)(ws + WS_H32) + (size_t)m * DM, (bf16_t*)(ws + WS_HBF) + (size_t)m * DM, lane);
+        store_row(v, nullptr, (bf16_t*)(ws + WS_HBF) + (size_t)m * DM, lane);
     }
 }
 
@@ -617,16 +625,39 @@
     if (fq < 2) uf = *(const LAS bf16x8*)(U + (mt * 16 + fr) * 256 + g * 16 + fq * 8);
     const bf16_t* btp = BT + (size_t)(g * 256 + fr) * 32 + fq * 8;
     LAS bf16_t* xp = X + (mt * 16 + fr) * XS + wg * 256 + fq * 4;
-#pragma unroll 4
+    bf16x8 bf[16];
+#pragma unroll
+    for (int nt = 0; nt < 16; ++nt) bf[nt] = *(const bf16x8*)(btp + nt * 16 * 32);
+#pragma unroll
     for (int nt = 0; nt < 16; ++nt) {
-        const bf16x8 bf = *(const bf16x8*)(btp + nt * 16 * 32);
         f32x4 acc = {0.f, 0.f, 0.f, 0.f};
-        acc = mfma16(bf, uf, acc);
+        acc = mfma16(bf[nt], uf, acc);
         u32x2 wv; wv.x = pk2(acc[0], acc[1]); wv.y = pk2(acc[2], acc[3]);
         *(LAS u32x2*)(xp + nt * 16) = wv;
     }
 }
 
+template <bool WRITE>
+__device__ __forceinline__ void s5_recur(LAS bf16_t* xq, int XS, int r, float lr_, float li_, float& xr, float& xi) {
+    unsigned bw[32];
+#pragma unroll
+    for (int k = 0; k < 32; ++k) bw[k] = *(const LAS unsigned*)(xq + k * XS);
+    if (r == 0) {
+#pragma unroll
+        for (int s = 0; s < 32; ++s) {
+            const float nr = fmaf(lr_, xr, fmaf(-li_, xi, bflo(bw[s]))), ni = fmaf(lr_, xi, fmaf(li_, xr, bfhi(bw[s])));
+            xr = nr; xi = ni;
+            if (WRITE) *(LAS unsigned*)(xq + s * XS) = pk2(xr, xi);
+        }
+    } else {
+#pragma unroll
+        for (int s = 31; s >= 0; --s) {
+            const float nr = fmaf(lr_, xr, fmaf(-li_, xi, bflo(bw[s]))), ni = fmaf(lr_, xi, fmaf(li_, xr, bfhi(bw[s])));
+            xr = nr; xi = ni;
+            if (WRITE) *(LAS unsigned*)(xq + s * XS) = pk2(xr, xi);
+        }
+    }
+}
 __device__ __forceinline__ void s5e_item(int item, const bf16_t* __restrict__ proj, const float* __restrict__ tab  , const bf16_t* __restrict__ BT,
                                          float* __restrict__ E, LAS unsigned char* lds, int tid) {
     const int ch = item & (S5NCH - 1), b = item / S5NCH;
@@ -637,97 +668,88 @@
     __syncthreads();
     const int gl = tid >> 7, r = (tid >> 6) & 1, p = tid & 63;
     const int lane = tid & 63, w = tid >> 6, fr = lane & 15, fq = lane >> 4;
+#pragma unroll 1
     for (int qd = 0; qd < 4; ++qd) {
+        const int g = qd * 4 + gl;
+        const f32x4 t0 = *(const f32x4*)(tab + (size_t)((r * 16 + g) * 64 + p) * 8);
         s5_bu_tiles(U, BT, X, XS, qd, w, fr, fq);
         __syncthreads();
-        const int g = qd * 4 + gl;
-        const f32x4 t0 = *(const f32x4*)(tab + (size_t)((r * 16 + g) * 64 + p) * 8); const float lr_ = t0[0], li_ = t0[1];
         float xr = 0.f, xi = 0.f;
-        const LAS bf16_t* xq = X + gl * 256 + r * 128 + p * 2;
-#pragma unroll 8
-        for (int s = 0; s < S5T; ++s) {
-            const int si = r ? (S5T - 1 - s) : s;
-            const unsigned wv = *(const LAS unsigned*)(xq + si * XS);
-            const float nr = fmaf(lr_, xr, fmaf(-li_, xi, bflo(wv))), ni = fmaf(lr_, xi, fmaf(li_, xr, bfhi(wv)));
-            xr = nr; xi = ni;
-        }
+        s5_recur<false>(X + gl * 256 + r * 128 + p * 2, XS, r, t0[0], t0[1], xr, xi);
         float2 ev; ev.x = xr; ev.y = xi;
         ((float2*)E)[(size_t)(((b * S5NCH + ch) * 16 + g) * 2 + r) * 64 + p] = ev;
         __syncthreads();
     }
 }
 __device__ __forceinline__ void s5out_item(int item, const bf16_t* __restrict__ proj, const float* __restrict__ tab, const bf16_t* __restrict__ BT,
-                                           const float* __restrict__ cre  , const float* __restrict__ cim, const float* __restrict__ dvec, const bf16_t* __restrict__ wgluT, const float* __restrict__ bglu,
+                                           const bf16_t* __restrict__ CT  , const float* __restrict__ dvec, const bf16_t* __restrict__ wgluT, const float* __restrict__ bglu,
                                            const float* __restrict__ CIN, bf16_t* __restrict__ mix, LAS unsigned char* lds, int tid) {
     const int ch = item & (S5NCH - 1), b = item / S5NCH;
-    constexpr int XS = 1032, CS = 264, YS = 264;
+    constexpr int XS = 1032, YS = 264;
     LAS bf16_t* U = (LAS bf16_t*)lds;
     LAS bf16_t* X = (LAS bf16_t*)(lds + 16384);
-    LAS bf16_t* Ct = (LAS bf16_t*)(lds + 16384 + 66048);
-    LAS bf16_t* Y = (LAS bf16_t*)(lds + 16384 + 66048 + 33792);
+    LAS bf16_t* Y = (LAS bf16_t*)(lds + 16384 + 66048);
     s5_load_u(proj, b, ch, U, tid);
     const int gl = tid >> 7, r = (tid >> 6) & 1, p = tid & 63;
     const int lane = tid & 63, w = tid >> 6, fr = lane & 15, fq = lane >> 4;
+    const int wg = w >> 1, mt = w & 1;
+    __syncthreads();
+#pragma unroll 1
     for (int qd = 0; qd < 4; ++qd) {
-        __syncthreads();
-#pragma unroll
-        for (int i = 0; i < 16; ++i) { const int id = tid + NTHR * i, pp = id & 63, cc = (id >> 6) & 15, gg = (id >> 10) & 3, rr = id >> 12;
-            const size_t ci = (size_t)((rr * 16 + qd * 4 + gg) * 16 + cc) * 64 + pp;
-            *(LAS unsigned*)(Ct + (gg * 16 + cc) * CS + rr * 128 + pp * 2) = pk2(cre[ci], -cim[ci]); }
+        const int g = qd * 4 + gl, gq = qd * 4 + wg;
+        const f32x4 t0 = *(const f32x4*)(tab + (size_t)((r * 16 + g) * 64 + p) * 8);
+        const float2 cin = ((const float2*)CIN)[(size_t)(((b * S5NCH + ch) * 16 + g) * 2 + r) * 64 + p];
+        bf16x8 cf[8];
+#pragma unroll
+        for (int ks = 0; ks < 8; ++ks) cf[ks] = *(const bf16x8*)(CT + (size_t)(gq * 16 + fr) * 256 + ks * 32 + fq * 8);
         s5_bu_tiles(U, BT, X, XS, qd, w, fr, fq);
         __syncthreads();
-        const int g = qd * 4 + gl;
-        {
-            const f32x4 t0 = *(const f32x4*)(tab + (size_t)((r * 16 + g) * 64 + p) * 8); const float lr_ = t0[0], li_ = t0[1];
-            const float2 cin = ((const float2*)CIN)[(size_t)(((b * S5NCH + ch) * 16 + g) * 2 + r) * 64 + p];
-            float xr = cin.x, xi = cin.y;
-            LAS bf16_t* xq = X + gl * 256 + r * 128 + p * 2;
-#pragma unroll 8
-            for (int s = 0; s < S5T; ++s) {
-                const int si = r ? (S5T - 1 - s) : s;
-                const unsigned wv = *(const LAS unsigned*)(xq + si * XS);
-                const float nr = fmaf(lr_, xr, fmaf(-li_, xi, bflo(wv))), ni = fmaf(lr_, xi, fmaf(li_, xr, bfhi(wv)));
-                xr = nr; xi = ni;
-                *(LAS unsigned*)(xq + si * XS) = pk2(xr, xi);
-            }
-        }
+        float xr = cin.x, xi = cin.y;
+        s5_recur<true>(X + gl * 256 + r * 128 + p * 2, XS, r, t0[0], t0[1], xr, xi);
         __syncthreads();
         {
-            const int wg = w >> 1, mt = w & 1, gq = qd * 4 + wg;
-            const LAS bf16_t* ap = X + (mt * 16 + fr) * XS + wg * 256 + fq * 8;
-            const LAS bf16_t* bp = Ct + (wg * 16 + fr) * CS + fq * 8;
+            const LAS bf16_t* xp = X + (mt * 16 + fr) * XS + wg * 256 + fq * 8;
             f32x4 acc = {0.f, 0.f, 0.f, 0.f};
 #pragma unroll
-            for (int ks = 0; ks < 8; ++ks) acc = mfma16(*(const LAS bf16x8*)(ap + ks * 32), *(const LAS bf16x8*)(bp + ks * 32), acc);
-            const int chn = gq * 16 + fr; const float dv = dvec[chn];
-#pragma unroll
-            for (int jj = 0; jj < 4; ++jj) { const int s = mt * 16 + fq * 4 + jj;
-                const float uu = __uint_as_float(((unsigned)U[s * 256 + chn]) << 16);
-                const float yv = acc[jj] + dv * uu;
+            for (int ks = 0; ks < 8; ++ks) acc = mfma16(cf[ks], *(const LAS bf16x8*)(xp + ks * 32), acc);
+            const int s = mt * 16 + fr, chn = gq * 16 + fq * 4;
+            const f32x4 dv = *(const f32x4*)(dvec + chn);
+            const u32x2 uw = *(const LAS u32x2*)(U + s * 256 + chn);
+            const float uu[4] = {bflo(uw.x), bfhi(uw.x), bflo(uw.y), bfhi(uw.y)};
+            float gl4[4];
+#pragma unroll
+            for (int jj = 0; jj < 4; ++jj) {
+                const float yv = acc[jj] + dv[jj] * uu[jj];
                 const float t = 0.7978845608028654f * (yv + 0.044715f * yv * yv * yv);
-                const float gel = yv * (1.f - 1.f / (1.f + __expf(2.f * t)));
-                Y[s * YS + chn] = (bf16_t)f2bf(gel); }
-        }
-    }
-    __syncthreads();
+                gl4[jj] = yv * (1.f - 1.f / (1.f + __expf(2.f * t)));
+            }
+            u32x2 yw; yw.x = pk2(gl4[0], gl4[1]); yw.y = pk2(gl4[2], gl4[3]);
+            *(LAS u32x2*)(Y + s * YS + chn) = yw;
+        }
+        __syncthreads();
+    }
     {
-        const int mt = w & 1;
-        bf16x8 af[8];
-#pragma unroll
-        for (int ks = 0; ks < 8; ++ks) af[ks] = *(const LAS bf16x8*)(Y + (mt * 16 + fr) * YS + ks * 32 + fq * 8);
+        bf16x8 yf[8];
+#pragma unroll
+        for (int ks = 0; ks < 8; ++ks) yf[ks] = *(const LAS bf16x8*)(Y + (mt * 16 + fr) * YS + ks * 32 + fq * 8);
+        const int s = mt * 16 + fr;
+        bf16_t* orow = mix + (size_t)(b * SEQ + ch * S5T + s) * DM + 256;
 #pragma unroll
         for (int i = 0; i < 4; ++i) {
-            const int nt = (w >> 1) * 4 + i, n = nt * 16 + fr;
-            const bf16_t* bp = wgluT + (size_t)n * 256 + fq * 8;
+            const int nt = (w >> 1) * 4 + i;
+            const bf16_t* ap = wgluT + (size_t)(nt * 16 + fr) * 256 + fq * 8;
             f32x4 acc = {0.f, 0.f, 0.f, 0.f};
 #pragma unroll
-            for (int ks = 0; ks < 8; ++ks) acc = mfma16(af[ks], *(const bf16x8*)(bp + ks * 32), acc);
-            const float bg = bglu[n];
-#pragma unroll
-            for (int jj = 0; jj < 4; ++jj) { const int s = mt * 16 + fq * 4 + jj;
-                const float yv = __uint_as_float(((unsigned)Y[s * YS + n]) << 16);
-                const float outv = yv / (1.f + __expf(-(acc[jj] + bg)));
-                mix[(size_t)(b * SEQ + ch * S5T + s) * DM + 256 + n] = (bf16_t)f2bf(outv); }
+            for (int ks = 0; ks < 8; ++ks) acc = mfma16(*(const bf16x8*)(ap + ks * 32), yf[ks], acc);
+            const int n0 = nt * 16 + fq * 4;
+            const f32x4 bg = *(const f32x4*)(bglu + n0);
+            const u32x2 yw = *(const LAS u32x2*)(Y + s * YS + n0);
+            const float yv[4] = {bflo(yw.x), bfhi(yw.x), bflo(yw.y), bfhi(yw.y)};
+            float ov[4];
+#pragma unroll
+            for (int jj = 0; jj < 4; ++jj) ov[jj] = yv[jj] / (1.f + __expf(-(acc[jj] + bg[jj])));
+            u32x2 ow; ow.x = pk2(ov[0], ov[1]); ow.y = pk2(ov[2], ov[3]);
+            *(u32x2*)(orow + n0) = ow;
         }
     }
     __syncthreads();
@@ -801,7 +823,7 @@
             for (int j = 0; j < 4; ++j) vn[j] = ((const f32x4*)(pre + (size_t)(m + NGW) * DM))[lane + 64 * j];
         }
         ln_rows4(v, a.in[17] + l * DM, a.in[18] + l * DM, lane);
-        store_row(v, (float*)(ws + WS_H32) + (size_t)m * DM, (bf16_t*)(ws + WS_HBF) + (size_t)m * DM, lane);
+        store_row(v, nullptr, (bf16_t*)(ws + WS_HBF) + (size_t)m * DM, lane);
         float sp[16];
 #pragma unroll
         for (int eg = 0; eg < 4; ++eg) {
@@ -903,18 +925,18 @@
     unsigned char* ws = a.ws;
     const int lane = tid & 63, wave = tid >> 6;
     const int gw = blockIdx.x * NWAVES + wave, NGW = gridDim.x * NWAVES;
-    const float* h32 = (const float*)(ws + WS_H32); const int* slotmap = (const int*)(ws + WS_SLOT); const bf16_t* contrib = (const bf16_t*)(ws + WS_RB);
+    const bf16_t* hbf = (const bf16_t*)(ws + WS_HBF); const int* slotmap = (const int*)(ws + WS_SLOT); const bf16_t* contrib = (const bf16_t*)(ws + WS_RB);
     const bool last = (l == 1);
-    f32x4 vn[4]; int slot_n = -1;
+    u32x2 vn[4]; int slot_n = -1;
     if (gw < MTOK) {
 #pragma unroll
-        for (int j = 0; j < 4; ++j) vn[j] = ((const f32x4*)(h32 + (size_t)gw * DM))[lane + 64 * j];
+        for (int j = 0; j < 4; ++j) vn[j] = ((const u32x2*)(hbf + (size_t)gw * DM))[lane + 64 * j];
         slot_n = slotmap[(size_t)gw * NE + (lane & 15)];
     }
     for (int m = gw; m < MTOK; m += NGW) {
         f32x4 v[4];
 #pragma unroll
-        for (int j = 0; j < 4; ++j) v[j] = vn[j] * ALPHA;
+        for (int j = 0; j < 4; ++j) { v[j][0] = bflo(vn[j].x) * ALPHA; v[j][1] = bfhi(vn[j].x) * ALPHA; v[j][2] = bflo(vn[j].y) * ALPHA; v[j][3] = bfhi(vn[j].y) * ALPHA; }
         const int myslot = slot_n;
         unsigned bal = (unsigned)(__ballot(myslot >= 0) & 0xffffull);
         int r0 = -1, r1 = -1, r2 = -1, r3 = -1;
@@ -939,7 +961,7 @@
             for (int j = 0; j < 4; ++j) c3[j] = ((const u32x2*)(contrib + (size_t)r3 * DM))[lane + 64 * j]; }
         if (m + NGW < MTOK) {
 #pragma unroll
-            for (int j = 0; j < 4; ++j) vn[j] = ((const f32x4*)(h32 + (size_t)(m + NGW) * DM))[lane + 64 * j];
+            for (int j = 0; j < 4; ++j) vn[j] = ((const u32x2*)(hbf + (size_t)(m + NGW) * DM))[lane + 64 * j];
             slot_n = slotmap[(size_t)(m + NGW) * NE + (lane & 15)];
         }
 #pragma unroll
@@ -957,7 +979,7 @@
         }
         ln_rows4(v, a.in[23] + l * DM, a.in[24] + l * DM, lane);
         if (last) store_row(v, a.out + (size_t)m * DM, nullptr, lane);
-        else store_row(v, (float*)(ws + WS_H32) + (size_t)m * DM, (bf16_t*)(ws + WS_HBF) + (size_t)m * DM, lane);
+        else store_row(v, nullptr, (bf16_t*)(ws + WS_HBF) + (size_t)m * DM, lane);
     }
 }
 
@@ -1061,14 +1083,14 @@
         constexpr int XD = ((REP_MASK >> 14) & 3) ? 512 : 0, XOFD = ((REP_MASK >> 14) & 1) ? 0 : 512;
         for (int it0 = blockIdx.x; it0 < 1024 + XD; it0 += gridDim.x) {
             const int it = it0 < 1024 ? it0 : it0 - 1024 + XOFD;
-            if (it < 512) s5out_item(it, proj, tab, (const bf16_t*)(ws + WS_S5BT) + (size_t)l * 4096 * 32, a.in[10] + (size_t)l * 32768, a.in[11] + (size_t)l * 32768, a.in[12] + l * 256,
+            if (it < 512) s5out_item(it, proj, tab, (const bf16_t*)(ws + WS_S5BT) + (size_t)l * 4096 * 32, (const bf16_t*)(ws + WS_S5CT) + (size_t)l * 65536, a.in[12] + l * 256,
                                      (const bf16_t*)(ws + WS_WGLU) + (size_t)l * 65536, a.in[14] + l * 256, (const float*)(ws + WS_S5C), mix, lds, tid);
             else retout_item(it - 512, proj, (const float*)(ws + WS_STF), (const float*)(ws + WS_STB), mix, a.in[4] + l * 8, lds, tid);
         }
     } else if constexpr (K == 4) {
         pg8::Gemm g{mix, (const bf16_t*)(ws + WS_WOUT) + (size_t)l * DM * DM, MTOK, DM, DM};
         pg8::StaticOrder S; S.init(MTOK, DM, (int)gridDim.x, (int)blockIdx.x);
-        pg8::EpiResF32 E{(const float*)(ws + WS_H32), (float*)(ws + WS_RA), DM, ALPHA};
+        pg8::EpiResF32 E{(const bf16_t*)(ws + WS_HBF), (float*)(ws + WS_RA), DM, ALPHA};
         pg8::gemm_phase<pg8::EpiResF32, pg8::StaticOrder, true, true>(lds, g, S, E);
     } else if constexpr (K == 5) {
         phase_ln1_router(a, l, lds, tid);
@@ -1111,7 +1133,7 @@
     PH_BEGIN(1 + 10 * L + 6) for (int rep = 0; rep <= ((REP_MASK >> 6) & 1); ++rep) run_phase<L, 6>(a, lds, tid); PH_END(1 + 10 * L + 6) \
     PH_BEGIN(1 + 10 * L + 7) for (int rep = 0; rep <= ((REP_MASK >> 7) & 1); ++rep) run_phase<L, 7>(a, lds, tid); PH_END(1 + 10 * L + 7) \
     PH_BEGIN(1 + 10 * L + 8) for (int rep = 0; rep <= ((REP_MASK >> 8) & 1); ++rep) run_phase<L, 8>(a, lds, tid); PH_END(1 + 10 * L + 8) \
-    PH_BEGIN(1 + 10 * L + 9) for (int rep = 0; rep <= ((REP_MASK >> 9) & 1); ++rep) run_phase<L, 9>(a, lds, tid); PH_END(1 + 10 * L + 9)
+    PH_BEGIN(1 + 10 * L + 9) for (int rep = 0; rep <= (((REP_MASK >> 9) & 1) && L == 1 ? 1 : 0); ++rep) run_phase<L, 9>(a, lds, tid); PH_END(1 + 10 * L + 9)
     LAYER(0)
     LAYER(1)
 #undef LAYER
```

Result: faster. 1.816 ms (-10.6%).
